# Kernel tuning notes

Measured on AMD Instinct MI355X. Metric: run time of the kernel, lower is better.

The kernel has to match this reference:

```python
"""One inference step (DEPTH trunk layers) of a hybrid chunk-causal streaming encoder with parallel head groups.

Per layer (pre-RMSNorm, adaLN shift/scale/gate from the per-sequence conditioning c, plain residual adds):
  x += 1/2 * gate1 * SwiGLU_1(mod(rmsnorm(x)))                      (macaron half-step FFN)
  h  = mod(rmsnorm(x)); z = h @ w_in  (one combined input projection, columns split among head groups)
       group A (512 wide, 4 heads): HGRN2 gated linear recurrence with state expansion (per-token causal, chunkwise form)
       group B (512 wide, 8 q heads / 2 kv heads): sliding-window (128 = 2 chunks) GQA with per-head sinks and ALiBi, banded chunk blocks
  x += gate2 * concat(A, B) @ w_out
  x += 1/2 * gate3 * SwiGLU_2(mod(rmsnorm(x)))
final RMSNorm.

Inputs:
  x_prompt (BATCH, SEQ, D_MODEL), x_sample (DEC_BATCH, DEC_SEQ, D_MODEL)
  state_hgrn (DEPTH, DEC_BATCH, HG_HEADS, HG_DK, HG_DV)
  cache_k, cache_v (DEPTH, DEC_BATCH, min(WINDOW, PAST_LEN), SW_KV, SW_HD)   newest rows of the window
  c_prompt (BATCH, D_MODEL), c_sample (DEC_BATCH, D_MODEL)
  weights (see setup_inputs)
Returns the tuple:
  y_prompt (BATCH, SEQ, D_MODEL), y_sample (DEC_BATCH, DEC_SEQ, D_MODEL),
  new_state_hgrn_prompt (DEPTH, BATCH, HG_HEADS, HG_DK, HG_DV),
  new_cache_k_prompt, new_cache_v_prompt (DEPTH, BATCH, WINDOW, SW_KV, SW_HD),
  new_state_hgrn_sample (DEPTH, DEC_BATCH, HG_HEADS, HG_DK, HG_DV),
  new_cache_k_sample, new_cache_v_sample (DEPTH, DEC_BATCH, WINDOW, SW_KV, SW_HD)
"""
import jax, jax.numpy as jnp
from jax import lax

D_MODEL = 1024
BATCH = 16
SEQ = 4096
DEPTH = 1
DEC_BATCH = 32
DEC_SEQ = 64
PAST_LEN = 2048

CHUNK = 64
D_HG = 512
HG_HEADS = 4
HG_DK = 128
HG_DV = 128
D_SW = 512
SW_HEADS = 8
SW_KV = 2
SW_GROUP = SW_HEADS // SW_KV
SW_HD = 64
WINDOW = 128
N_WIN = WINDOW // CHUNK
D_FF = 2816
D_IN = 4 * D_HG + (SW_HEADS + 2 * SW_KV) * SW_HD
N_MOD = 9
EPS = 1e-6


def rmsnorm(x, g):
    xf = x.astype(jnp.float32)
    y = xf * lax.rsqrt(jnp.mean(xf * xf, axis=-1, keepdims=True) + EPS)
    return (y * g.astype(jnp.float32)).astype(x.dtype)


def adaln(c, w, b):
    m = jax.nn.silu(c) @ w + b
    return jnp.split(m[:, None, :], N_MOD, axis=-1)


def modulate(x, g, shift, scale):
    return rmsnorm(x, g) * (1.0 + scale) + shift


def swiglu(h, w_up, w_down):
    gate, up = jnp.split(h @ w_up, 2, axis=-1)
    return (jax.nn.silu(gate) * up) @ w_down


def hgrn_lower_bound(lb_logits, layer):
    p = jax.nn.softmax(lb_logits.astype(jnp.float32), axis=0)
    return jnp.cumsum(p, axis=0)[layer]


def alibi_slopes():
    return jnp.exp2(-8.0 * jnp.arange(1, SW_HEADS + 1, dtype=jnp.float32) / SW_HEADS)


def in_projection(h, w_in, lb):
    lead = h.shape[:-1]
    o1 = 4 * D_HG
    o2 = o1 + SW_HEADS * SW_HD
    o3 = o2 + SW_KV * SW_HD
    q, f, i, og, sq, sk, sv = jnp.split(h @ w_in, [D_HG, 2 * D_HG, 3 * D_HG, o1, o2, o3], axis=-1)
    forget = lb + (1.0 - lb) * jax.nn.sigmoid(f.astype(jnp.float32))
    heads = lambda t, d: t.reshape(*lead, -1, d)
    hq = heads(jax.nn.silu(q.astype(jnp.float32)), HG_DK)
    hk = heads(1.0 - forget, HG_DK)
    hg = heads(jnp.log(forget), HG_DK)
    hv = heads(i.astype(jnp.float32), HG_DV)
    return hq, hk, hv, hg, heads(og, HG_DV), heads(sq, SW_HD), heads(sk, SW_HD), heads(sv, SW_HD)


def hgrn_chunk(S, q, k, v, g):
    L = q.shape[2]
    b = jnp.cumsum(g, axis=2)
    inter = jnp.einsum('bhtk,bhkv->bhtv', q * jnp.exp(b), S)
    causal = jnp.tril(jnp.ones((L, L), dtype=bool))
    diff = b[:, :, :, None, :] - b[:, :, None, :, :]
    decay = jnp.exp(jnp.where(causal[:, :, None], diff, -jnp.inf))
    A = jnp.einsum('bhtk,bhsk,bhtsk->bhts', q, k, decay)
    o = inter + jnp.einsum('bhts,bhsv->bhtv', A, v)
    b_last = b[:, :, -1:, :]
    S_new = jnp.exp(b_last[:, :, 0, :])[..., None] * S + jnp.einsum('bhsk,bhsv->bhkv', k * jnp.exp(b_last - b), v)
    return S_new, o


def hgrn_prompt(q, k, v, g):
    B, S_len = q.shape[:2]
    nc = S_len // CHUNK
    blocks = lambda t: t.reshape(B, nc, CHUNK, HG_HEADS, t.shape[-1]).transpose(1, 0, 3, 2, 4)
    S0 = jnp.zeros((B, HG_HEADS, HG_DK, HG_DV), jnp.float32)
    S_fin, o = lax.scan(lambda S, inp: hgrn_chunk(S, *inp), S0, (blocks(q), blocks(k), blocks(v), blocks(g)))
    o = o.transpose(1, 0, 3, 2, 4).reshape(B, S_len, HG_HEADS, HG_DV)
    return o, S_fin


def hgrn_readout(o, og, g_norm):
    y = rmsnorm(o, g_norm) * jax.nn.silu(og.astype(jnp.float32))
    return y.reshape(*o.shape[:-2], D_HG)


def sink_attention(q, k, v, q_pos, k_pos, k_valid, sinks):
    B, N, Lq = q.shape[:3]
    qg = q.reshape(B, N, Lq, SW_KV, SW_GROUP, SW_HD)
    s = jnp.einsum('bnqhgd,bnshd->bnhgqs', qg, k).astype(jnp.float32) * (SW_HD ** -0.5)
    slopes = alibi_slopes().reshape(SW_KV, SW_GROUP)
    dist = jnp.abs(q_pos[:, :, None] - k_pos[:, None, :]).astype(jnp.float32)
    s = s - slopes[None, None, :, :, None, None] * dist[None, :, None, None, :, :]
    s = jnp.where(k_valid[None, :, None, None, None, :], s, -jnp.inf)
    sink = sinks.astype(jnp.float32).reshape(SW_KV, SW_GROUP)[None, None, :, :, None, None]
    m = jnp.maximum(jnp.max(s, axis=-1, keepdims=True), sink)
    p = jnp.exp(s - m)
    p = p / (jnp.sum(p, axis=-1, keepdims=True) + jnp.exp(sink - m))
    o = jnp.einsum('bnhgqs,bnshd->bnqhgd', p.astype(v.dtype), v)
    return o.reshape(B, N, Lq, SW_HEADS * SW_HD)


def band_blocks(t):
    B, S_len = t.shape[:2]
    nc = S_len // CHUNK
    tp = jnp.pad(t, ((0, 0), (WINDOW, 0), (0, 0), (0, 0))).reshape(B, nc + N_WIN, CHUNK, SW_KV, SW_HD)
    return jnp.concatenate([tp[:, j:j + nc] for j in range(N_WIN + 1)], axis=2)


def mixer_prompt(h, w_in, lb, g_hgrn, sinks, w_out):
    B, S_len, _ = h.shape
    nc = S_len // CHUNK
    hq, hk, hv, hg, og, sq, sk, sv = in_projection(h, w_in, lb)
    o_hg, S_fin = hgrn_prompt(hq, hk, hv, hg)
    y_hg = hgrn_readout(o_hg, og, g_hgrn)
    q_pos = jnp.arange(nc)[:, None] * CHUNK + jnp.arange(CHUNK)[None, :]
    k_pos = jnp.arange(nc)[:, None] * CHUNK - WINDOW + jnp.arange((N_WIN + 1) * CHUNK)[None, :]
    y_sw = sink_attention(sq.reshape(B, nc, CHUNK, SW_HEADS, SW_HD), band_blocks(sk), band_blocks(sv),
                          q_pos, k_pos, k_pos >= 0, sinks).reshape(B, S_len, D_SW)
    out = jnp.concatenate([y_hg.astype(h.dtype), y_sw.astype(h.dtype)], axis=-1) @ w_out
    return out, S_fin, sk[:, -WINDOW:], sv[:, -WINDOW:]


def mixer_sample(h, S0, k_cache, v_cache, w_in, lb, g_hgrn, sinks, w_out):
    B, L, _ = h.shape
    hq, hk, hv, hg, og, sq, sk, sv = in_projection(h, w_in, lb)
    tr = lambda t: t.transpose(0, 2, 1, 3)
    S_new, o = hgrn_chunk(S0.astype(jnp.float32), tr(hq), tr(hk), tr(hv), tr(hg))
    y_hg = hgrn_readout(tr(o), og, g_hgrn)
    n_cache = k_cache.shape[1]
    k_all = jnp.concatenate([k_cache.astype(sk.dtype), sk], axis=1)
    v_all = jnp.concatenate([v_cache.astype(sv.dtype), sv], axis=1)
    q_pos = (n_cache + jnp.arange(L))[None, :]
    k_pos = jnp.arange(n_cache + L)[None, :]
    y_sw = sink_attention(sq.reshape(B, 1, L, SW_HEADS, SW_HD), k_all[:, None], v_all[:, None],
                          q_pos, k_pos, k_pos >= 0, sinks).reshape(B, L, D_SW)
    out = jnp.concatenate([y_hg.astype(h.dtype), y_sw.astype(h.dtype)], axis=-1) @ w_out
    return out, S_new, k_all[:, -WINDOW:], v_all[:, -WINDOW:]


def block(x, c, mix, w_ada, b_ada, g_ffn1, w_up1, w_down1, g_mix, g_ffn2, w_up2, w_down2):
    sh1, sc1, gt1, sh2, sc2, gt2, sh3, sc3, gt3 = adaln(c, w_ada, b_ada)
    x = x + 0.5 * gt1 * swiglu(modulate(x, g_ffn1, sh1, sc1), w_up1, w_down1)
    m, S_new, k_new, v_new = mix(modulate(x, g_mix, sh2, sc2))
    x = x + gt2 * m
    x = x + 0.5 * gt3 * swiglu(modulate(x, g_ffn2, sh3, sc3), w_up2, w_down2)
    return x, S_new, k_new, v_new


def setup_inputs(seed: int = 0) -> dict:
    key = jax.random.key(seed)
    ks = jax.random.split(key, 24)
    nrm = lambda k, shape, s=1.0: jax.random.normal(k, shape, jnp.float32) * s
    n_win = min(WINDOW, PAST_LEN)
    return {
        'x_prompt': nrm(ks[0], (BATCH, SEQ, D_MODEL)),
        'x_sample': nrm(ks[1], (DEC_BATCH, DEC_SEQ, D_MODEL)),
        'state_hgrn': nrm(ks[2], (DEPTH, DEC_BATCH, HG_HEADS, HG_DK, HG_DV), 0.5),
        'cache_k': nrm(ks[3], (DEPTH, DEC_BATCH, n_win, SW_KV, SW_HD)),
        'cache_v': nrm(ks[4], (DEPTH, DEC_BATCH, n_win, SW_KV, SW_HD)),
        'c_prompt': nrm(ks[5], (BATCH, D_MODEL)),
        'c_sample': nrm(ks[6], (DEC_BATCH, D_MODEL)),
        'w_ada': nrm(ks[7], (DEPTH, D_MODEL, N_MOD * D_MODEL), D_MODEL ** -0.5),
        'b_ada': nrm(ks[8], (DEPTH, N_MOD * D_MODEL), 0.01),
        'g_ffn1': 1.0 + nrm(ks[9], (DEPTH, D_MODEL), 0.02),
        'w_up1': nrm(ks[10], (DEPTH, D_MODEL, 2 * D_FF), D_MODEL ** -0.5),
        'w_down1': nrm(ks[11], (DEPTH, D_FF, D_MODEL), D_FF ** -0.5),
        'g_mix': 1.0 + nrm(ks[12], (DEPTH, D_MODEL), 0.02),
        'w_in': nrm(ks[13], (DEPTH, D_MODEL, D_IN), D_MODEL ** -0.5),
        'lb_logits': nrm(ks[14], (DEPTH + 1, D_HG), 0.1),
        'g_hgrn': 1.0 + nrm(ks[15], (DEPTH, HG_DV), 0.02),
        'sinks': nrm(ks[16], (DEPTH, SW_HEADS), 0.5),
        'w_out': nrm(ks[17], (DEPTH, D_MODEL, D_MODEL), D_MODEL ** -0.5),
        'g_ffn2': 1.0 + nrm(ks[18], (DEPTH, D_MODEL), 0.02),
        'w_up2': nrm(ks[19], (DEPTH, D_MODEL, 2 * D_FF), D_MODEL ** -0.5),
        'w_down2': nrm(ks[20], (DEPTH, D_FF, D_MODEL), D_FF ** -0.5),
        'g_final': 1.0 + nrm(ks[21], (D_MODEL,), 0.02),
    }


def reference(x_prompt, x_sample, state_hgrn, cache_k, cache_v, c_prompt, c_sample,
              w_ada, b_ada, g_ffn1, w_up1, w_down1, g_mix, w_in, lb_logits, g_hgrn, sinks,
              w_out, g_ffn2, w_up2, w_down2, g_final):
    xp, xs = x_prompt, x_sample
    sp_list, kp_list, vp_list, ss_list, ks_list, vs_list = [], [], [], [], [], []
    for l in range(DEPTH):
        lb = hgrn_lower_bound(lb_logits, l)
        ffn = (w_ada[l], b_ada[l], g_ffn1[l], w_up1[l], w_down1[l], g_mix[l], g_ffn2[l], w_up2[l], w_down2[l])
        mix_p = lambda h: mixer_prompt(h, w_in[l], lb, g_hgrn[l], sinks[l], w_out[l])
        mix_s = lambda h: mixer_sample(h, state_hgrn[l], cache_k[l], cache_v[l], w_in[l], lb, g_hgrn[l], sinks[l], w_out[l])
        xp, sp, kp, vp = block(xp, c_prompt, mix_p, *ffn)
        xs, ss, kss, vss = block(xs, c_sample, mix_s, *ffn)
        sp_list.append(sp); kp_list.append(kp); vp_list.append(vp)
        ss_list.append(ss); ks_list.append(kss); vs_list.append(vss)
    y_prompt = rmsnorm(xp, g_final)
    y_sample = rmsnorm(xs, g_final)
    new_state_hgrn_prompt = jnp.stack(sp_list)
    new_cache_k_prompt = jnp.stack(kp_list)
    new_cache_v_prompt = jnp.stack(vp_list)
    new_state_hgrn_sample = jnp.stack(ss_list)
    new_cache_k_sample = jnp.stack(ks_list)
    new_cache_v_sample = jnp.stack(vs_list)
    return (y_prompt, y_sample, new_state_hgrn_prompt, new_cache_k_prompt, new_cache_v_prompt, new_state_hgrn_sample, new_cache_k_sample, new_cache_v_sample)
```

## Files before the change

### kernel.hip

```cpp
#include <hip/hip_runtime.h>
#include <hip/hip_cooperative_groups.h>
#include <cstdio>
namespace cg = cooperative_groups;

#ifndef MK_LAUNCHES
#define MK_LAUNCHES 1
#endif

#define LAS __attribute__((address_space(3)))
typedef unsigned short bf16_t;
typedef short bf16x8 __attribute__((ext_vector_type(8)));
typedef float f32x4 __attribute__((ext_vector_type(4)));
typedef unsigned u32x4 __attribute__((ext_vector_type(4)));
typedef unsigned u32x2 __attribute__((ext_vector_type(2)));

constexpr int TP = 65536, TS = 2048, T = TP + TS, DM = 1024, DFF = 2816, DIN = 2816, NB = 48, NMOD = 9216;
constexpr int LDS_BYTES = 131072 + 8192;
constexpr int NPHASE = 11;

constexpr size_t O_Y = 0, O_STP = (size_t)T * DM, O_CKP = O_STP + 16 * 4 * 16384, O_CVP = O_CKP + 16 * 16384, O_STS = O_CVP + 16 * 16384,
                 O_CKS = O_STS + 32 * 4 * 16384, O_CVS = O_CKS + 32 * 16384;
constexpr size_t W_UP1 = 0, W_DN1 = W_UP1 + (size_t)2 * DFF * DM * 2, W_IN = W_DN1 + (size_t)DM * DFF * 2, W_OUT = W_IN + (size_t)DIN * DM * 2,
                 W_UP2 = W_OUT + (size_t)DM * DM * 2, W_DN2 = W_UP2 + (size_t)2 * DFF * DM * 2, W_MOD = W_DN2 + (size_t)DM * DFF * 2,
                 W_ZERO = W_MOD + (size_t)NB * NMOD * 4, W_H = W_ZERO + 65536, W_BIG = W_H + (size_t)T * DM * 2;
constexpr size_t Z_Q = 0, Z_K = Z_Q + (size_t)T * 512 * 2, Z_V = Z_K + (size_t)T * 512 * 2, Z_OG = Z_V + (size_t)T * 512 * 2, Z_SQ = Z_OG + (size_t)T * 512 * 2,
                 Z_G = Z_SQ + (size_t)T * 512 * 2, Z_SK = Z_G + (size_t)T * 512 * 4, Z_SV = Z_SK + (size_t)T * 128 * 2, Z_END = Z_SV + (size_t)T * 128 * 2;
constexpr size_t W_SSEG = W_BIG + Z_END, W_DSEG = W_SSEG + (size_t)64 * 4 * 16384 * 4, W_HB2 = W_DSEG + (size_t)64 * 4 * 128 * 4, W_SSQ = W_HB2 + (size_t)T * DM * 2  , W_SHWI = W_SSQ + (size_t)2 * T * 4  ,
                 W_SHWU = W_SHWI + (size_t)256 * DIN * 4  , W_ASH = W_SHWU + (size_t)256 * 2 * DFF * 4  , WS_NEED = W_ASH + (size_t)2 * 256 * DM * 2;

struct Params {
    const float *x_p, *x_s, *state, *cache_k, *cache_v, *c_p, *c_s, *w_ada, *b_ada, *g_ffn1, *w_up1, *w_down1, *g_mix, *w_in, *lb_logits, *g_hgrn, *sinks, *w_out,
        *g_ffn2, *w_up2, *w_down2, *g_final;
    float* out;
    unsigned char* ws;
    int ph_lo, ph_hi;
};

typedef float f32x2 __attribute__((ext_vector_type(2)));
typedef __bf16 bf16x2_t __attribute__((ext_vector_type(2)));
__device__ __forceinline__ unsigned cvt_pk_bf16(float lo, float hi) { const f32x2 v = {lo, hi}; return __builtin_bit_cast(unsigned, __builtin_convertvector(v, bf16x2_t)); }
__device__ __forceinline__ float bf_lo(unsigned w) { return __uint_as_float(w << 16); }
__device__ __forceinline__ float bf_hi(unsigned w) { return __uint_as_float(w & 0xffff0000u); }
__device__ __forceinline__ float bf2f(bf16_t b) { return __uint_as_float(((unsigned)b) << 16); }
__device__ __forceinline__ float fsilu(float v) { return v * __builtin_amdgcn_rcpf(1.0f + __expf(-v)); }
__device__ __forceinline__ int batch_of_row(int row) { return row < TP ? (row >> 12) : 16 + ((row - TP) >> 6); }

namespace pg8 {
constexpr int BM = 256, BK = 64, HALF = 128, HTB = HALF * BK * 2, STAGE_BYTES = 8 * HTB, NXCD = 8, WGM = 8;
__device__ __forceinline__ int lds_byte(int r, int c) { const int st = (r >> 4) * 2 + (c >> 5), rr = r & 15, cc = c & 31, ob = rr * 64 + cc * 2; return st * 1024 + (ob ^ (((ob >> 9) & 1) << 5)); }
__device__ __forceinline__ void stage_rc(int b, int& R, int& C) { const int st = b / 1024, sb = b % 1024, swz = sb ^ (((sb >> 9) & 1) << 5); R = (st >> 1) * 16 + swz / 64; C = (st & 1) * 32 + (swz % 64) / 2; }
__device__ __forceinline__ int perm32(int rho) { const int n = rho >> 4, i = rho & 15; return 8 * (i >> 2) + 4 * n + (i & 3); }
struct Unit { int pm, pn; };
struct Gemm { const bf16_t* A; const bf16_t* Bt; int M, N, K; };
struct StaticOrder {
    int nM, nN, nwg, G, c;
    __device__ void init(int M, int N, int G_, int c_) { nM = M / BM; nN = N / BM; nwg = nM * nN; G = G_; c = c_; }
    __device__ bool next(int i, Unit& u) const {
        const long L = (long)i * G + c; if (L >= nwg) return false;
        int wgid = (int)L; { const int q = nwg / NXCD, r = nwg % NXCD, xcd = wgid % NXCD, off = wgid / NXCD; wgid = (xcd < r ? xcd * (q + 1) : r * (q + 1) + (xcd - r) * q) + off; }
        const int nig = WGM * nN, gid = wgid / nig, fm = gid * WGM, gsz = (nM - fm) < WGM ? (nM - fm) : WGM;
        u.pm = fm + ((wgid % nig) % gsz); u.pn = (wgid % nig) / gsz; return true;
    }
};

template <class Epi>
__device__ __forceinline__ void gemm_phase(LAS unsigned char* lds, const Gemm g, const StaticOrder& S, const Epi& E) {
    const int tid = threadIdx.x, wid = __builtin_amdgcn_readfirstlane(tid >> 6), lane = tid & 63, wr = wid >> 2, wc = wid & 3, fr = lane & 15, fq = lane >> 4;
    const int K = g.K, nt = K / BK;
    unsigned voffA[2], voffB[2];
#pragma unroll
    for (int i = 0; i < 2; ++i) { int R, C; stage_rc(tid * 16 + i * 8192, R, C); const int Rb = Epi::PERM ? ((R & ~31) + perm32(R & 31)) : R;
        voffA[i] = (unsigned)(R * K + C) * 2u; voffB[i] = (unsigned)(Rb * K + C) * 2u; }
    const size_t kstep = (size_t)(BK * 2);
    const size_t hstep = (size_t)HALF * K * 2;
    const size_t tstep = 2 * hstep;
    const unsigned ldsw = (unsigned)wid * 1024u;
    const int aoff = lds_byte(wr * 64 + fr, fq * 8), boff = lds_byte(wc * 32 + fr, fq * 8);
#define PG8_SA(b, h) (((b) * 2 + (h)) * HTB)
#define PG8_SB(b, h) ((4 + (b) * 2 + (h)) * HTB)
#define PG8_STAGE(bufoff, gbase, voff) do { _Pragma("unroll") for (int _i = 0; _i < 2; ++_i) \
        __builtin_amdgcn_global_load_lds((const unsigned*)((const char*)(gbase) + (voff)[_i]), (LAS unsigned*)(lds + (bufoff) + ldsw + _i * 8192), 16, 0, 0); } while (0)
#define PG8_LDA(dst, b, h) do { _Pragma("unroll") for (int m = 0; m < 4; ++m) _Pragma("unroll") for (int k = 0; k < 2; ++k) dst[m][k] = *(const LAS bf16x8*)(lds + PG8_SA(b, h) + aoff + m * 2048 + k * 1024); } while (0)
#define PG8_LDB(dst, b, h) do { _Pragma("unroll") for (int n = 0; n < 2; ++n) _Pragma("unroll") for (int k = 0; k < 2; ++k) dst[n][k] = *(const LAS bf16x8*)(lds + PG8_SB(b, h) + boff + n * 2048 + k * 1024); } while (0)
#define PG8_MMA(ai, bj, At, Bt) do { __builtin_amdgcn_s_setprio(1); _Pragma("unroll") for (int m = 0; m < 4; ++m) _Pragma("unroll") for (int n = 0; n < 2; ++n) _Pragma("unroll") for (int k = 0; k < 2; ++k) \
        acc[ai][bj][m][n] = __builtin_amdgcn_mfma_f32_16x16x32_bf16(Bt[n][k], At[m][k], acc[ai][bj][m][n], 0, 0, 0); __builtin_amdgcn_s_setprio(0); } while (0)
#define PG8_WAIT_V(n) asm volatile("s_waitcnt vmcnt(" #n ")" ::: "memory")
#define PG8_WAIT_L(n) asm volatile("s_waitcnt lgkmcnt(" #n ")" ::: "memory")
#define PG8_BAR __builtin_amdgcn_s_barrier()
#define PG8_SCHED __builtin_amdgcn_sched_barrier(0)
    Unit cur, nxt; int ui = 0;
    if (!S.next(0, cur)) return;
    f32x4 acc[2][2][4][2];
#pragma unroll
    for (int a = 0; a < 2; ++a)
#pragma unroll
        for (int b = 0; b < 2; ++b)
#pragma unroll
            for (int m = 0; m < 4; ++m)
#pragma unroll
                for (int n = 0; n < 2; ++n) acc[a][b][m][n] = (f32x4){0.f, 0.f, 0.f, 0.f};
    bf16x8 At[4][2], B0[2][2], B1[2][2];
    const char* cA = (const char*)g.A + (size_t)cur.pm * tstep; const char* cB = (const char*)g.Bt + (size_t)cur.pn * tstep;
    PG8_STAGE(PG8_SB(0, 0), cB, voffB); PG8_STAGE(PG8_SA(0, 0), cA, voffA); PG8_STAGE(PG8_SB(0, 1), cB + hstep, voffB); PG8_STAGE(PG8_SA(0, 1), cA + hstep, voffA);
    if (wr == 1) PG8_BAR;
    PG8_WAIT_V(4); PG8_BAR;
    PG8_STAGE(PG8_SB(1, 0), cB + kstep, voffB); PG8_STAGE(PG8_SA(1, 0), cA + kstep, voffA); PG8_STAGE(PG8_SB(1, 1), cB + hstep + kstep, voffB);
    PG8_WAIT_V(6); PG8_BAR;
    for (;;) {
        const bool has_next = S.next(ui + 1, nxt);
        const char* nA = has_next ? (const char*)g.A + (size_t)nxt.pm * tstep : cA; const char* nB = has_next ? (const char*)g.Bt + (size_t)nxt.pn * tstep : cB;
        for (int t = 0; t < nt; t += 2) {
            const bool last = (t == nt - 2);
            const char* a1 = cA + (size_t)(t + 1) * kstep;
            const char* a2 = last ? nA : cA + (size_t)(t + 2) * kstep; const char* b2 = last ? nB : cB + (size_t)(t + 2) * kstep;
            const char* a3 = a2 + kstep; const char* b3 = b2 + kstep;
            PG8_LDB(B0, 0, 0); PG8_SCHED; PG8_LDA(At, 0, 0); PG8_STAGE(PG8_SA(1, 1), a1 + hstep, voffA);
            PG8_WAIT_L(8); PG8_BAR; PG8_WAIT_L(0); PG8_MMA(0, 0, At, B0); PG8_BAR; PG8_SCHED;
            PG8_LDB(B1, 0, 1); PG8_STAGE(PG8_SB(0, 0), b2, voffB);
            PG8_BAR; PG8_WAIT_L(0); PG8_MMA(0, 1, At, B1); PG8_BAR;
            PG8_LDA(At, 0, 1); PG8_STAGE(PG8_SA(0, 0), a2, voffA);
            PG8_BAR; PG8_WAIT_L(0); PG8_MMA(1, 0, At, B0); PG8_BAR; PG8_SCHED;
            PG8_STAGE(PG8_SB(0, 1), b2 + hstep, voffB);
            PG8_WAIT_V(6); PG8_BAR; PG8_MMA(1, 1, At, B1); PG8_BAR;
            PG8_LDB(B0, 1, 0); PG8_SCHED; PG8_LDA(At, 1, 0); PG8_STAGE(PG8_SA(0, 1), a2 + hstep, voffA);
            PG8_WAIT_L(8); PG8_BAR; PG8_WAIT_L(0); PG8_MMA(0, 0, At, B0); PG8_BAR; PG8_SCHED;
            PG8_LDB(B1, 1, 1); PG8_STAGE(PG8_SB(1, 0), b3, voffB);
            PG8_BAR; PG8_WAIT_L(0); PG8_MMA(0, 1, At, B1); PG8_BAR;
            PG8_LDA(At, 1, 1); PG8_STAGE(PG8_SA(1, 0), a3, voffA);
            PG8_BAR; PG8_WAIT_L(0); PG8_MMA(1, 0, At, B0); PG8_BAR; PG8_SCHED;
            PG8_STAGE(PG8_SB(1, 1), b3 + hstep, voffB);
            PG8_WAIT_V(6); PG8_BAR; PG8_MMA(1, 1, At, B1); PG8_BAR;
        }
        E(acc, cur, wr, wc, fr, fq);
        if (!has_next) break;
#pragma unroll
        for (int a = 0; a < 2; ++a)
#pragma unroll
            for (int b = 0; b < 2; ++b)
#pragma unroll
                for (int m = 0; m < 4; ++m)
#pragma unroll
                    for (int n = 0; n < 2; ++n) acc[a][b][m][n] = (f32x4){0.f, 0.f, 0.f, 0.f};
        cur = nxt; cA = nA; cB = nB; ++ui;
    }
    PG8_WAIT_V(0);
    if (wr == 0) PG8_BAR;
    PG8_BAR;
#undef PG8_SA
#undef PG8_SB
#undef PG8_STAGE
#undef PG8_LDA
#undef PG8_LDB
#undef PG8_MMA
#undef PG8_WAIT_V
#undef PG8_WAIT_L
#undef PG8_BAR
#undef PG8_SCHED
}
}
using pg8::Unit;

struct EpiSwiglu {
    static constexpr bool PERM = true;
    bf16_t* H; const float* ssq; const float* shw;
    __device__ __forceinline__ void operator()(const f32x4 (&acc)[2][2][4][2], const Unit& u, int wr, int wc, int fr, int fq) const {
        const int row0 = u.pm * 256 + wr * 64 + fr, col0 = u.pn * 128 + wc * 32 + 8 * fq;
#pragma unroll
        for (int ai = 0; ai < 2; ++ai) {
            f32x4 sg[2], su[2];
            if (ssq) {
                const int b = u.pm < 256 ? (u.pm >> 4) : 16 + (u.pm - 256) * 4 + ai * 2 + wr;
                const float* sp = shw + (size_t)b * (2 * DFF) + u.pn * 256 + wc * 32 + 8 * fq;
                sg[0] = *(const f32x4*)sp; sg[1] = *(const f32x4*)(sp + 4); su[0] = *(const f32x4*)(sp + 128); su[1] = *(const f32x4*)(sp + 132);
            }
#pragma unroll
            for (int m = 0; m < 4; ++m) {
                const int row = row0 + ai * 128 + m * 16;
                bf16_t* rowp = H + (size_t)row * DFF + col0;
                const float r = ssq ? rsqrtf(ssq[row] * (1.0f / DM) + 1e-6f) : 1.0f;
                float v[8];
#pragma unroll
                for (int n = 0; n < 2; ++n)
#pragma unroll
                    for (int j = 0; j < 4; ++j) {
                        float g = acc[ai][0][m][n][j], uu = acc[ai][1][m][n][j];
                        if (ssq) { g = g * r + sg[n][j]; uu = uu * r + su[n][j]; }
                        v[n * 4 + j] = fsilu(g) * uu;
                    }
                u32x4 w; w.x = cvt_pk_bf16(v[0], v[1]); w.y = cvt_pk_bf16(v[2], v[3]); w.z = cvt_pk_bf16(v[4], v[5]); w.w = cvt_pk_bf16(v[6], v[7]);
                *(u32x4*)rowp = w;
            }
        }
    }
};
struct EpiPlainF32 {
    static constexpr bool PERM = false;
    float* C; int ldc;
    __device__ __forceinline__ void operator()(const f32x4 (&acc)[2][2][4][2], const Unit& u, int wr, int wc, int fr, int fq) const {
        const int col0 = u.pn * 256 + wc * 32 + 4 * fq;
#pragma unroll
        for (int ai = 0; ai < 2; ++ai)
#pragma unroll
            for (int m = 0; m < 4; ++m) {
                float* op = C + (size_t)(u.pm * 256 + ai * 128 + wr * 64 + m * 16 + fr) * ldc + col0;
#pragma unroll
                for (int bj = 0; bj < 2; ++bj)
#pragma unroll
                    for (int n = 0; n < 2; ++n) *(f32x4*)(op + bj * 128 + n * 16) = acc[ai][bj][m][n];
            }
    }
};
struct EpiResid {
    static constexpr bool PERM = false;
    const float* xa; const float* xb; float* out; const float* gate;
    bf16_t* an; const float* gn; const float* scn; float* ssq;
    float coef; int pad_;
    __device__ __forceinline__ void operator()(const f32x4 (&acc)[2][2][4][2], const Unit& u, int wr, int wc, int fr, int fq) const {
        const int col0 = u.pn * 256 + wc * 32 + 4 * fq;
        const float* const xa = this->xa; const float* const xb = this->xb; float* const out = this->out; const float* const gate = this->gate; const float coef = this->coef;
        bf16_t* const an = this->an; const float* const gn = this->gn; const float* const scn = this->scn; float* const ssq = this->ssq;
#pragma unroll
        for (int ai = 0; ai < 2; ++ai) {
            const int b = u.pm < 256 ? (u.pm >> 4) : 16 + (u.pm - 256) * 4 + ai * 2 + wr;
            const float* gp = gate + (size_t)b * NMOD + col0;
            f32x4 gv[2][2], gs[2][2];
#pragma unroll
            for (int bj = 0; bj < 2; ++bj)
#pragma unroll
                for (int n = 0; n < 2; ++n) {
                    gv[bj][n] = *(const f32x4*)(gp + bj * 128 + n * 16) * coef;
                    if (an) gs[bj][n] = *(const f32x4*)(gn + col0 + bj * 128 + n * 16) * (*(const f32x4*)(scn + (size_t)b * NMOD + col0 + bj * 128 + n * 16) + 1.0f);
                }
#pragma unroll
            for (int mh = 0; mh < 2; ++mh) {
                f32x4 xv[2][2][2];
#pragma unroll
                for (int mi = 0; mi < 2; ++mi) {
                    const int row = u.pm * 256 + ai * 128 + wr * 64 + (2 * mh + mi) * 16 + fr;
                    const float* bp = (row < TP ? xa + (size_t)row * DM : xb + (size_t)(row - TP) * DM) + col0;
#pragma unroll
                    for (int bj = 0; bj < 2; ++bj)
#pragma unroll
                        for (int n = 0; n < 2; ++n) xv[mi][bj][n] = *(const f32x4*)(bp + bj * 128 + n * 16);
                }
#pragma unroll
                for (int mi = 0; mi < 2; ++mi) {
                    const int m = 2 * mh + mi;
                    const int row = u.pm * 256 + ai * 128 + wr * 64 + m * 16 + fr;
                    float* op = out + (size_t)row * DM + col0;
                    float sq = 0.f;
#pragma unroll
                    for (int bj = 0; bj < 2; ++bj)
#pragma unroll
                        for (int n = 0; n < 2; ++n) {
                            const f32x4 x = xv[mi][bj][n] + gv[bj][n] * acc[ai][bj][m][n];
                            *(f32x4*)(op + bj * 128 + n * 16) = x;
                            if (an) {
                                sq += x[0] * x[0] + x[1] * x[1] + x[2] * x[2] + x[3] * x[3];
                                const f32x4 y = x * gs[bj][n];
                                u32x2 w; w.x = cvt_pk_bf16(y[0], y[1]); w.y = cvt_pk_bf16(y[2], y[3]);
                                *(u32x2*)(an + (size_t)row * DM + col0 + bj * 128 + n * 16) = w;
                            }
                        }
                    if (an) { sq += __shfl_xor(sq, 16); sq += __shfl_xor(sq, 32); if (fq == 0) __hip_atomic_fetch_add(ssq + row, sq, __ATOMIC_RELAXED, __HIP_MEMORY_SCOPE_AGENT); }
                }
            }
        }
    }
};
struct EpiInproj {
    static constexpr bool PERM = true;
    unsigned char* big; const float* lbl; float* out; const float* ssq; const float* shw;
    __device__ __forceinline__ void store8(bf16_t* p, const f32x4& a, const f32x4& b) const {
        u32x4 w; w.x = cvt_pk_bf16(a[0], a[1]); w.y = cvt_pk_bf16(a[2], a[3]); w.z = cvt_pk_bf16(b[0], b[1]); w.w = cvt_pk_bf16(b[2], b[3]); *(u32x4*)p = w;
    }
    __device__ __forceinline__ void operator()(const f32x4 (&acc_)[2][2][4][2], const Unit& u, int wr, int wc, int fr, int fq) const {
        const int row0 = u.pm * 256 + wr * 64 + fr, cw = wc * 32 + 8 * fq;
        const int pn = u.pn;
        f32x4 acc[2][2][4][2];
#pragma unroll
        for (int ai = 0; ai < 2; ++ai) {
            const int b = u.pm < 256 ? (u.pm >> 4) : 16 + (u.pm - 256) * 4 + ai * 2 + wr;
            const float* sp = shw + (size_t)b * DIN + pn * 256 + cw;
            f32x4 sh[2][2];
#pragma unroll
            for (int bj = 0; bj < 2; ++bj) { sh[bj][0] = *(const f32x4*)(sp + bj * 128); sh[bj][1] = *(const f32x4*)(sp + bj * 128 + 4); }
#pragma unroll
            for (int m = 0; m < 4; ++m) {
                const float r = rsqrtf(ssq[row0 + ai * 128 + m * 16] * (1.0f / DM) + 1e-6f);
#pragma unroll
                for (int bj = 0; bj < 2; ++bj)
#pragma unroll
                    for (int n = 0; n < 2; ++n) acc[ai][bj][m][n] = acc_[ai][bj][m][n] * r + sh[bj][n];
            }
        }
        if (pn == 2 || pn == 3) {
            bf16_t* zk = (bf16_t*)(big + Z_K); float* zg = (float*)(big + Z_G);
#pragma unroll
            for (int bj = 0; bj < 2; ++bj) {
                const int cc = (pn - 2) * 256 + bj * 128 + cw;
                float lb[8];
#pragma unroll
                for (int j = 0; j < 8; ++j) lb[j] = 1.0f / (1.0f + __expf(lbl[512 + cc + j] - lbl[cc + j]));
#pragma unroll
                for (int ai = 0; ai < 2; ++ai)
#pragma unroll
                    for (int m = 0; m < 4; ++m) {
                        const size_t row = (size_t)(row0 + ai * 128 + m * 16);
                        f32x4 kk[2], gg[2];
#pragma unroll
                        for (int n = 0; n < 2; ++n)
#pragma unroll
                            for (int j = 0; j < 4; ++j) {
                                const float f = acc[ai][bj][m][n][j], l = lb[n * 4 + j];
                                const float e = __expf(-f), sg = __builtin_amdgcn_rcpf(1.0f + e);
                                const float forget = l + (1.0f - l) * sg;
                                kk[n][j] = (1.0f - l) * (1.0f - sg);
                                gg[n][j] = __logf(forget);
                            }
                        store8(zk + row * 512 + cc, kk[0], kk[1]);
                        *(f32x4*)(zg + row * 512 + cc) = gg[0]; *(f32x4*)(zg + row * 512 + cc + 4) = gg[1];
                    }
            }
        } else if (pn == 10) {
#pragma unroll
            for (int bj = 0; bj < 2; ++bj) {
                bf16_t* z = (bf16_t*)(big + (bj ? Z_SV : Z_SK));
#pragma unroll
                for (int ai = 0; ai < 2; ++ai) {
                    float* cp = nullptr;
                    if (u.pm < 256) { if ((u.pm & 15) == 15 && ai == 1) cp = out + (bj ? O_CVP : O_CKP) + (size_t)(u.pm >> 4) * 16384 + (size_t)(wr * 64) * 128; }
                    else cp = out + (bj ? O_CVS : O_CKS) + (size_t)((u.pm - 256) * 4 + ai * 2 + wr) * 16384 + (size_t)64 * 128;
#pragma unroll
                    for (int m = 0; m < 4; ++m) {
                        const size_t row = (size_t)(row0 + ai * 128 + m * 16);
                        store8(z + row * 128 + cw, acc[ai][bj][m][0], acc[ai][bj][m][1]);
                        if (cp) { float* q = cp + (size_t)(m * 16 + fr) * 128 + cw; *(f32x4*)q = acc[ai][bj][m][0]; *(f32x4*)(q + 4) = acc[ai][bj][m][1]; }
                    }
                }
            }
        } else {
            const bool isq = pn < 2 || pn == 6 || pn == 7;
            const size_t zoff = pn < 2 ? Z_Q : (pn < 6 ? Z_V : (pn < 8 ? Z_OG : Z_SQ));
            const int cbase = (pn & 1) * 256;
            bf16_t* z = (bf16_t*)(big + zoff);
#pragma unroll
            for (int bj = 0; bj < 2; ++bj)
#pragma unroll
                for (int ai = 0; ai < 2; ++ai)
#pragma unroll
                    for (int m = 0; m < 4; ++m) {
                        const size_t row = (size_t)(row0 + ai * 128 + m * 16);
                        f32x4 a = acc[ai][bj][m][0], b = acc[ai][bj][m][1];
                        if (isq) {
#pragma unroll
                            for (int j = 0; j < 4; ++j) { a[j] = fsilu(a[j]); b[j] = fsilu(b[j]); }
                        }
                        store8(z + row * 512 + cbase + bj * 128 + cw, a, b);
                    }
        }
    }
};

__device__ __forceinline__ void cvt_tile(const float* src, bf16_t* dst, int K, int N, int mode, int tile, LAS float* tl) {
    const int tid = threadIdx.x;
    const int ntn = N >> 6, tk = tile / ntn, tn = tile - tk * ntn, k0 = tk * 64, n0 = tn * 64;
#pragma unroll
    for (int i = 0; i < 2; ++i) {
        const int r = (tid >> 4) + 32 * i, c4 = (tid & 15) * 4;
        const f32x4 v = *(const f32x4*)(src + (size_t)(k0 + r) * N + n0 + c4);
        tl[r * 65 + c4 + 0] = v[0]; tl[r * 65 + c4 + 1] = v[1]; tl[r * 65 + c4 + 2] = v[2]; tl[r * 65 + c4 + 3] = v[3];
    }
    __syncthreads();
    const int n = tid >> 3, kq = tid & 7;
    float v[8];
#pragma unroll
    for (int j = 0; j < 8; ++j) v[j] = tl[(kq * 8 + j) * 65 + n];
    int nd = n0 + n;
    if (mode == 1) { if (nd < DFF) nd = 256 * (nd >> 7) + (nd & 127); else { const int uu = nd - DFF; nd = 256 * (uu >> 7) + 128 + (uu & 127); } }
    u32x4 w; w.x = cvt_pk_bf16(v[0], v[1]); w.y = cvt_pk_bf16(v[2], v[3]); w.z = cvt_pk_bf16(v[4], v[5]); w.w = cvt_pk_bf16(v[6], v[7]);
    *(u32x4*)(dst + (size_t)nd * K + k0 + kq * 8) = w;
    __syncthreads();
}

__device__ __forceinline__ void adaln_strip(const Params& p, int strip, LAS unsigned char* lds) {
    LAS float* sc = (LAS float*)lds;
    const int tid = threadIdx.x, col = tid & 63, kg = tid >> 6;
    float acc[NB];
#pragma unroll
    for (int b = 0; b < NB; ++b) acc[b] = 0.f;
    for (int ch = 0; ch < 4; ++ch) {
        __syncthreads();
        for (int e = tid; e < NB * 256; e += 512) {
            const int b = e >> 8, kk = e & 255;
            const float c = b < 16 ? p.c_p[b * DM + ch * 256 + kk] : p.c_s[(b - 16) * DM + ch * 256 + kk];
            sc[kk * NB + b] = c / (1.0f + expf(-c));
        }
        __syncthreads();
        for (int kk = 0; kk < 32; ++kk) {
            const int kl = kg * 32 + kk, k = ch * 256 + kl;
            const float w = p.w_ada[(size_t)k * NMOD + strip * 64 + col];
            const LAS f32x4* s4 = (const LAS f32x4*)(sc + kl * NB);
#pragma unroll
            for (int b4 = 0; b4 < NB / 4; ++b4) { const f32x4 s = s4[b4]; acc[4 * b4] += s[0] * w; acc[4 * b4 + 1] += s[1] * w; acc[4 * b4 + 2] += s[2] * w; acc[4 * b4 + 3] += s[3] * w; }
        }
    }
    __syncthreads();
    LAS float* red = (LAS float*)lds;
#pragma unroll
    for (int b = 0; b < NB; ++b) red[(kg * NB + b) * 64 + col] = acc[b];
    __syncthreads();
    float* mod = (float*)(p.ws + W_MOD);
    for (int e = tid; e < NB * 64; e += 512) {
        const int b = e >> 6, c = e & 63;
        float s = 0.f;
#pragma unroll
        for (int g = 0; g < 8; ++g) s += red[(g * NB + b) * 64 + c];
        mod[(size_t)b * NMOD + strip * 64 + c] = s + p.b_ada[strip * 64 + c];
    }
    __syncthreads();
}

__device__ __forceinline__ void phase0(const Params& p, LAS unsigned char* lds) {
    if (blockIdx.x < 144) adaln_strip(p, blockIdx.x, lds);
    {
        const size_t n4 = (size_t)32 * 64 * 128 / 4;
        for (size_t i = (size_t)blockIdx.x * 512 + threadIdx.x; i < 2 * n4; i += (size_t)gridDim.x * 512) {
            const int which = i >= n4; const size_t j = which ? i - n4 : i;
            const size_t sb = j / 2048, r = j % 2048;
            const f32x4 v = *(const f32x4*)((which ? p.cache_v : p.cache_k) + sb * 16384 + 8192 + r * 4);
            *(f32x4*)(p.out + (which ? O_CVS : O_CKS) + sb * 16384 + r * 4) = v;
        }
    }
    for (int i = blockIdx.x * 512 + threadIdx.x; i < 16384; i += gridDim.x * 512) ((float*)(p.ws + W_ZERO))[i] = 0.f;
    for (int i = blockIdx.x * 512 + threadIdx.x; i < 2 * T; i += gridDim.x * 512) ((float*)(p.ws + W_SSQ))[i] = 0.f;
    LAS float* tl = (LAS float*)lds;
    for (int t = blockIdx.x; t < 5184; t += gridDim.x) {
        if (t < 1408) cvt_tile(p.w_up1, (bf16_t*)(p.ws + W_UP1), DM, 2 * DFF, 1, t, tl);
        else if (t < 2112) cvt_tile(p.w_down1, (bf16_t*)(p.ws + W_DN1), DFF, DM, 0, t - 1408, tl);
        else if (t < 2816) cvt_tile(p.w_in, (bf16_t*)(p.ws + W_IN), DM, DIN, 0, t - 2112, tl);
        else if (t < 3072) cvt_tile(p.w_out, (bf16_t*)(p.ws + W_OUT), DM, DM, 0, t - 2816, tl);
        else if (t < 4480) cvt_tile(p.w_up2, (bf16_t*)(p.ws + W_UP2), DM, 2 * DFF, 1, t - 3072, tl);
        else cvt_tile(p.w_down2, (bf16_t*)(p.ws + W_DN2), DFF, DM, 0, t - 4480, tl);
    }
}

__device__ __forceinline__ float wave_sum(float v) {
#pragma unroll
    for (int o = 32; o > 0; o >>= 1) v += __shfl_xor(v, o);
    return v;
}
__device__ __forceinline__ void norm_mod_row(const f32x4 (&v)[4], const float* gvec, const float* mrow, int shift_idx, int scale_idx, bf16_t* hrow, int lane) {
    float ss = 0.f;
#pragma unroll
    for (int i = 0; i < 4; ++i) ss += v[i][0] * v[i][0] + v[i][1] * v[i][1] + v[i][2] * v[i][2] + v[i][3] * v[i][3];
    ss = wave_sum(ss);
    const float rstd = rsqrtf(ss * (1.0f / DM) + 1e-6f);
#pragma unroll
    for (int i = 0; i < 2; ++i) {
        const int c0 = i * 512 + lane * 8;
        float y[8];
#pragma unroll
        for (int q = 0; q < 2; ++q) {
            const f32x4 g = *(const f32x4*)(gvec + c0 + 4 * q), sc = *(const f32x4*)(mrow + scale_idx * DM + c0 + 4 * q), sh = *(const f32x4*)(mrow + shift_idx * DM + c0 + 4 * q);
#pragma unroll
            for (int j = 0; j < 4; ++j) y[4 * q + j] = v[2 * i + q][j] * rstd * g[j] * (1.0f + sc[j]) + sh[j];
        }
        u32x4 w; w.x = cvt_pk_bf16(y[0], y[1]); w.y = cvt_pk_bf16(y[2], y[3]); w.z = cvt_pk_bf16(y[4], y[5]); w.w = cvt_pk_bf16(y[6], y[7]);
        *(u32x4*)(hrow + c0) = w;
    }
}
__device__ __forceinline__ void norm_mod_phase(const float* xa, const float* xb, const float* gvec, const float* mod, int shift_idx, int scale_idx, bf16_t* h) {
    const int wid = threadIdx.x >> 6, lane = threadIdx.x & 63, stride = gridDim.x * 8;
    for (int row = blockIdx.x * 8 + wid; row < T; row += 2 * stride) {
        const int row2 = row + stride; const bool has2 = row2 < T; const int r2 = has2 ? row2 : row;
        const float* s1 = row < TP ? xa + (size_t)row * DM : xb + (size_t)(row - TP) * DM;
        const float* s2 = r2 < TP ? xa + (size_t)r2 * DM : xb + (size_t)(r2 - TP) * DM;
        f32x4 v1[4], v2[4];
#pragma unroll
        for (int i = 0; i < 2; ++i) { v1[2 * i] = *(const f32x4*)(s1 + i * 512 + lane * 8); v1[2 * i + 1] = *(const f32x4*)(s1 + i * 512 + lane * 8 + 4); }
#pragma unroll
        for (int i = 0; i < 2; ++i) { v2[2 * i] = *(const f32x4*)(s2 + i * 512 + lane * 8); v2[2 * i + 1] = *(const f32x4*)(s2 + i * 512 + lane * 8 + 4); }
        norm_mod_row(v1, gvec, mod + (size_t)batch_of_row(row) * NMOD, shift_idx, scale_idx, h + (size_t)row * DM, lane);
        if (has2) norm_mod_row(v2, gvec, mod + (size_t)batch_of_row(r2) * NMOD, shift_idx, scale_idx, h + (size_t)r2 * DM, lane);
    }
}
__device__ __forceinline__ void final_norm_phase(float* x, const float* gvec) {
    const int wid = threadIdx.x >> 6, lane = threadIdx.x & 63, stride = gridDim.x * 8;
    for (int row = blockIdx.x * 8 + wid; row < T; row += 2 * stride) {
        const int row2 = row + stride; const bool has2 = row2 < T; const int r2 = has2 ? row2 : row;
        float* s1 = x + (size_t)row * DM; float* s2 = x + (size_t)r2 * DM;
        f32x4 v1[4], v2[4];
#pragma unroll
        for (int i = 0; i < 4; ++i) v1[i] = *(const f32x4*)(s1 + i * 256 + lane * 4);
#pragma unroll
        for (int i = 0; i < 4; ++i) v2[i] = *(const f32x4*)(s2 + i * 256 + lane * 4);
        float ss1 = 0.f, ss2 = 0.f;
#pragma unroll
        for (int i = 0; i < 4; ++i) { ss1 += v1[i][0] * v1[i][0] + v1[i][1] * v1[i][1] + v1[i][2] * v1[i][2] + v1[i][3] * v1[i][3]; ss2 += v2[i][0] * v2[i][0] + v2[i][1] * v2[i][1] + v2[i][2] * v2[i][2] + v2[i][3] * v2[i][3]; }
        ss1 = wave_sum(ss1); ss2 = wave_sum(ss2);
        const float r1 = rsqrtf(ss1 * (1.0f / DM) + 1e-6f), r2s = rsqrtf(ss2 * (1.0f / DM) + 1e-6f);
#pragma unroll
        for (int i = 0; i < 4; ++i) { const f32x4 g = *(const f32x4*)(gvec + i * 256 + lane * 4); *(f32x4*)(s1 + i * 256 + lane * 4) = v1[i] * r1 * g; if (has2) *(f32x4*)(s2 + i * 256 + lane * 4) = v2[i] * r2s * g; }
    }
}

constexpr int HG_QS = 0, HG_KS = 17408, HG_KT = 34816, HG_VT = 53248, HG_AS = 71680, HG_ST = 80896, HG_DEC = 115712, HG_TOT = 116224, HG_SSQ = 118272;
__device__ __forceinline__ f32x4 mfma16(bf16x8 a, bf16x8 b, f32x4 c) { return __builtin_amdgcn_mfma_f32_16x16x32_bf16(a, b, c, 0, 0, 0); }

__device__ __forceinline__ void hgrn_unit(const Params& p, int row0, int nc, int h, const float* S0, float* Sout, int mode, float* Dout, LAS unsigned char* lds) {
    unsigned char* big = p.ws + W_BIG;
    bf16_t* zq = (bf16_t*)(big + Z_Q); const bf16_t* zk = (const bf16_t*)(big + Z_K); const bf16_t* zv = (const bf16_t*)(big + Z_V);
    const bf16_t* zog = (const bf16_t*)(big + Z_OG); float* zg = (float*)(big + Z_G);
    bf16_t* ymix = (bf16_t*)(p.ws + W_H);
    LAS bf16_t* Qs = (LAS bf16_t*)(lds + HG_QS); LAS bf16_t* Ks = (LAS bf16_t*)(lds + HG_KS); LAS bf16_t* Kt = (LAS bf16_t*)(lds + HG_KT);
    LAS bf16_t* Vt = (LAS bf16_t*)(lds + HG_VT); LAS bf16_t* As = (LAS bf16_t*)(lds + HG_AS); LAS bf16_t* St = (LAS bf16_t*)(lds + HG_ST);
    LAS float* dec = (LAS float*)(lds + HG_DEC); LAS float* tot = (LAS float*)(lds + HG_TOT); LAS float* ssq = (LAS float*)(lds + HG_SSQ);
    const int tid = threadIdx.x, wid = __builtin_amdgcn_readfirstlane(tid >> 6), lane = tid & 63, fr = lane & 15, fq = lane >> 4;
    const int sg = wid >> 1, kc0 = (wid & 1) << 6, kcol = kc0 + lane;
    const int ttile = wid & 3, half = wid >> 2;
    const int vs = lane, v8 = wid;
    const unsigned lo_e = (unsigned)lane, lo_v = (unsigned)lane * 512u;

    __syncthreads();
    f32x4 Sacc[8];
#pragma unroll
    for (int vt = 0; vt < 8; ++vt) {
        {
            const float* sp = S0 + (size_t)(16 * wid) * 128 + 16 * vt;
            const unsigned so = (unsigned)fq * 512u + fr;
            Sacc[vt] = (f32x4){sp[so], sp[so + 128], sp[so + 256], sp[so + 384]};
        }
        u32x2 w; w.x = cvt_pk_bf16(Sacc[vt][0], Sacc[vt][1]); w.y = cvt_pk_bf16(Sacc[vt][2], Sacc[vt][3]);
        *(LAS u32x2*)(St + (16 * vt + fr) * 136 + 16 * wid + 4 * fq) = w;
    }
    float gg[16]; bf16_t qq[16], kk[16]; u32x4 vv[2];
    {
        const size_t ub = ((size_t)row0 + 16 * sg) * 512 + h * 128 + kc0;
        const float* gp = zg + ub; const bf16_t* qp = zq + ub; const bf16_t* kp = zk + ub;
#pragma unroll
        for (int i = 0; i < 16; ++i) { gg[i] = gp[i * 512 + lo_e]; qq[i] = qp[i * 512 + lo_e]; kk[i] = kp[i * 512 + lo_e]; }
        const bf16_t* vp = zv + (size_t)row0 * 512 + h * 128 + v8 * 8;
#pragma unroll
        for (int i = 0; i < 2; ++i) vv[i] = *(const u32x4*)(vp + i * 64 + lo_v);
    }
    float ecum = 1.0f;
    for (int c = 0; c < nc; ++c) {
        const size_t rowc = (size_t)row0 + (size_t)c * 64;
#pragma unroll
        for (int i = 1; i < 16; ++i) gg[i] += gg[i - 1];
        tot[sg * 128 + kcol] = gg[15];
        __syncthreads();
        {
            const float t0 = tot[kcol], t1 = tot[128 + kcol], t2 = tot[256 + kcol], t3 = tot[384 + kcol];
            const float off = (sg > 0 ? t0 : 0.f) + (sg > 1 ? t1 : 0.f) + (sg > 2 ? t2 : 0.f);
            const float blast = (t0 + t1) + (t2 + t3);
            const float edec = __expf(blast);
            if (sg == 0) dec[kcol] = edec;
            unsigned kt[8];
#pragma unroll
            for (int i = 0; i < 16; i += 2) {
                float kt2[2];
#pragma unroll
                for (int j = 0; j < 2; ++j) {
                    const float bb = off + gg[i + j];
                    const float eb = __expf(bb), einv = __expf(-bb);
                    const float qf = bf2f(qq[i + j]) * eb, kh = bf2f(kk[i + j]) * einv;
                    kt2[j] = kh * edec;
                    const int s = 16 * sg + i + j;
                    Qs[s * 136 + kcol] = (bf16_t)(cvt_pk_bf16(qf, 0.f) & 0xffffu);
                    Ks[s * 136 + kcol] = (bf16_t)(cvt_pk_bf16(kh, 0.f) & 0xffffu);
                    if (mode) (zq + (rowc + 16 * sg) * 512 + h * 128 + kc0)[(i + j) * 512 + lo_e] = (bf16_t)(cvt_pk_bf16(qf * ecum, 0.f) & 0xffffu);
                }
                kt[i >> 1] = cvt_pk_bf16(kt2[0], kt2[1]);
            }
            ecum *= edec;
            *(LAS u32x4*)(Kt + kcol * 72 + 16 * sg) = (u32x4){kt[0], kt[1], kt[2], kt[3]};
            *(LAS u32x4*)(Kt + kcol * 72 + 16 * sg + 8) = (u32x4){kt[4], kt[5], kt[6], kt[7]};
#pragma unroll
            for (int i = 0; i < 2; ++i) {
                const int vb = (v8 + 8 * i) * 8;
#pragma unroll
                for (int j = 0; j < 4; ++j) { const unsigned w = vv[i][j]; Vt[(vb + 2 * j) * 72 + vs] = (bf16_t)(w & 0xffffu); Vt[(vb + 2 * j + 1) * 72 + vs] = (bf16_t)(w >> 16); }
            }
        }
        {
            const size_t rown = (size_t)row0 + (size_t)(c + 1 < nc ? c + 1 : c) * 64;
            const size_t ub = (rown + 16 * sg) * 512 + h * 128 + kc0;
            const float* gp = zg + ub; const bf16_t* qp = zq + ub; const bf16_t* kp = zk + ub;
#pragma unroll
            for (int i = 0; i < 16; ++i) { gg[i] = gp[i * 512 + lo_e]; qq[i] = qp[i * 512 + lo_e]; kk[i] = kp[i * 512 + lo_e]; }
            const bf16_t* vp = zv + rown * 512 + h * 128 + v8 * 8;
#pragma unroll
            for (int i = 0; i < 2; ++i) vv[i] = *(const u32x4*)(vp + i * 64 + lo_v);
        }
        u32x2 og[4];
        const int trow = 16 * ttile + fr;
        {
            const bf16_t* ogp = zog + (rowc + 16 * ttile) * 512 + h * 128 + 64 * half;
            const unsigned lo_o = (unsigned)fr * 512u + 4u * fq;
#pragma unroll
            for (int i = 0; i < 4; ++i) og[i] = *(const u32x2*)(ogp + 16 * i + lo_o);
        }
        __syncthreads();
        bf16x8 Qf[4];
#pragma unroll
        for (int k4 = 0; k4 < 4; ++k4) Qf[k4] = *(const LAS bf16x8*)(Qs + trow * 136 + 32 * k4 + 8 * fq);
#pragma unroll
        for (int si = 0; si < 2; ++si) {
            const int st = 2 * half + si;
            f32x4 a = (f32x4){0.f, 0.f, 0.f, 0.f};
            if (st <= ttile) {
#pragma unroll
                for (int k4 = 0; k4 < 4; ++k4) { const bf16x8 Kf = *(const LAS bf16x8*)(Ks + (16 * st + fr) * 136 + 32 * k4 + 8 * fq); a = mfma16(Kf, Qf[k4], a); }
#pragma unroll
                for (int r = 0; r < 4; ++r) a[r] = (16 * st + 4 * fq + r <= trow) ? a[r] : 0.f;
            }
            u32x2 w; w.x = cvt_pk_bf16(a[0], a[1]); w.y = cvt_pk_bf16(a[2], a[3]);
            *(LAS u32x2*)(As + trow * 72 + 16 * st + 4 * fq) = w;
        }
        __syncthreads();
        f32x4 Oacc[4];
        {
            bf16x8 Af[2];
#pragma unroll
            for (int k2 = 0; k2 < 2; ++k2) Af[k2] = *(const LAS bf16x8*)(As + trow * 72 + 32 * k2 + 8 * fq);
            float sq = 0.f;
#pragma unroll
            for (int i = 0; i < 4; ++i) {
                const int vrow = 16 * (4 * half + i) + fr;
                f32x4 a = (f32x4){0.f, 0.f, 0.f, 0.f};
#pragma unroll
                for (int k2 = 0; k2 < 2; ++k2) { const bf16x8 Vf = *(const LAS bf16x8*)(Vt + vrow * 72 + 32 * k2 + 8 * fq); a = mfma16(Vf, Af[k2], a); }
#pragma unroll
                for (int k4 = 0; k4 < 4; ++k4) { const bf16x8 Sf = *(const LAS bf16x8*)(St + vrow * 136 + 32 * k4 + 8 * fq); a = mfma16(Sf, Qf[k4], a); }
                Oacc[i] = a;
                sq += a[0] * a[0] + a[1] * a[1] + a[2] * a[2] + a[3] * a[3];
            }
            sq += __shfl_xor(sq, 16); sq += __shfl_xor(sq, 32);
            if (fq == 0) ssq[trow * 2 + half] = sq;
            const f32x4 dk = *(const LAS f32x4*)(dec + 16 * wid + 4 * fq);
            bf16x8 Ktf[2];
#pragma unroll
            for (int k2 = 0; k2 < 2; ++k2) Ktf[k2] = *(const LAS bf16x8*)(Kt + (16 * wid + fr) * 72 + 32 * k2 + 8 * fq);
#pragma unroll
            for (int vt = 0; vt < 8; ++vt) {
                f32x4 s = Sacc[vt] * dk;
#pragma unroll
                for (int k2 = 0; k2 < 2; ++k2) { const bf16x8 Vf = *(const LAS bf16x8*)(Vt + (16 * vt + fr) * 72 + 32 * k2 + 8 * fq); s = mfma16(Ktf[k2], Vf, s); }
                Sacc[vt] = s;
            }
        }
        __syncthreads();
#pragma unroll
        for (int vt = 0; vt < 8; ++vt) {
            u32x2 w; w.x = cvt_pk_bf16(Sacc[vt][0], Sacc[vt][1]); w.y = cvt_pk_bf16(Sacc[vt][2], Sacc[vt][3]);
            *(LAS u32x2*)(St + (16 * vt + fr) * 136 + 16 * wid + 4 * fq) = w;
        }
        if (mode == 0) {
            const float tots = ssq[trow * 2] + ssq[trow * 2 + 1];
            const float r = rsqrtf(tots * (1.0f / 128.0f) + 1e-6f);
#pragma unroll
            for (int i = 0; i < 4; ++i) {
                const f32x4 gn = *(const f32x4*)(p.g_hgrn + 16 * (4 * half + i) + 4 * fq);
                const float o0 = Oacc[i][0] * r * gn[0] * bf_lo(og[i].x), o1 = Oacc[i][1] * r * gn[1] * bf_hi(og[i].x);
                const float o2 = Oacc[i][2] * r * gn[2] * bf_lo(og[i].y), o3 = Oacc[i][3] * r * gn[3] * bf_hi(og[i].y);
                u32x2 w; w.x = cvt_pk_bf16(o0, o1); w.y = cvt_pk_bf16(o2, o3);
                *(u32x2*)(ymix + (rowc + 16 * ttile) * DM + h * 128 + 64 * half + 16 * i + ((unsigned)fr * 1024u + 4u * fq)) = w;
            }
        } else {
#pragma unroll
            for (int i = 0; i < 4; ++i) *(f32x4*)(zg + (rowc + 16 * ttile) * 512 + h * 128 + 64 * half + 16 * i + ((unsigned)fr * 512u + 4u * fq)) = Oacc[i];
        }
    }
#pragma unroll
    for (int vt = 0; vt < 8; ++vt)
#pragma unroll
        for (int r = 0; r < 4; ++r) Sout[(size_t)(16 * wid + 4 * fq + r) * 128 + 16 * vt + fr] = Sacc[vt][r];
    if (Dout && sg == 0) Dout[kcol] = ecum;
    __syncthreads();
}

__device__ __forceinline__ void hgrn_fix_unit(const Params& p, int bh, int seg, LAS unsigned char* lds) {
    const unsigned char* big = p.ws + W_BIG;
    const bf16_t* zq = (const bf16_t*)(big + Z_Q); const bf16_t* zog = (const bf16_t*)(big + Z_OG); const float* zg = (const float*)(big + Z_G);
    const float* sseg = (const float*)(p.ws + W_SSEG) + (size_t)bh * 4 * 16384; const float* dseg = (const float*)(p.ws + W_DSEG) + (size_t)bh * 4 * 128;
    bf16_t* ymix = (bf16_t*)(p.ws + W_H);
    LAS bf16_t* St = (LAS bf16_t*)(lds + HG_ST); LAS float* ssq = (LAS float*)(lds + HG_SSQ);
    const int tid = threadIdx.x, wid = __builtin_amdgcn_readfirstlane(tid >> 6), lane = tid & 63, fr = lane & 15, fq = lane >> 4;
    const int ttile = wid & 3, half = wid >> 2, trow = 16 * ttile + fr, h = bh & 3;
    const size_t row0 = (size_t)(bh >> 2) * 4096 + (size_t)seg * 1024;
    __syncthreads();
    {
        f32x4 S[8];
        const unsigned so = (unsigned)fq * 512u + fr;
#pragma unroll
        for (int vt = 0; vt < 8; ++vt) { const float* sp = sseg + (size_t)(16 * wid) * 128 + 16 * vt; S[vt] = (f32x4){sp[so], sp[so + 128], sp[so + 256], sp[so + 384]}; }
        for (int j = 1; j <= seg; ++j) {
            if (j == seg && seg != 3) break;
            const f32x4 d = *(const f32x4*)(dseg + j * 128 + 16 * wid + 4 * fq);
            if (j == seg) {
                float* so_ = p.out + O_STP + (size_t)bh * 16384;
#pragma unroll
                for (int vt = 0; vt < 8; ++vt) { const float* sp = sseg + (size_t)j * 16384 + (size_t)(16 * wid) * 128 + 16 * vt; float* op = so_ + (size_t)(16 * wid) * 128 + 16 * vt;
                    op[so] = d[0] * S[vt][0] + sp[so]; op[so + 128] = d[1] * S[vt][1] + sp[so + 128]; op[so + 256] = d[2] * S[vt][2] + sp[so + 256]; op[so + 384] = d[3] * S[vt][3] + sp[so + 384]; }
            } else {
#pragma unroll
                for (int vt = 0; vt < 8; ++vt) { const float* sp = sseg + (size_t)j * 16384 + (size_t)(16 * wid) * 128 + 16 * vt;
                    S[vt] = (f32x4){d[0] * S[vt][0] + sp[so], d[1] * S[vt][1] + sp[so + 128], d[2] * S[vt][2] + sp[so + 256], d[3] * S[vt][3] + sp[so + 384]}; }
            }
        }
#pragma unroll
        for (int vt = 0; vt < 8; ++vt) { u32x2 w; w.x = cvt_pk_bf16(S[vt][0], S[vt][1]); w.y = cvt_pk_bf16(S[vt][2], S[vt][3]); *(LAS u32x2*)(St + (16 * vt + fr) * 136 + 16 * wid + 4 * fq) = w; }
    }
    __syncthreads();
    bf16x8 Sf[4][4];
#pragma unroll
    for (int i = 0; i < 4; ++i)
#pragma unroll
        for (int k4 = 0; k4 < 4; ++k4) Sf[i][k4] = *(const LAS bf16x8*)(St + (16 * (4 * half + i) + fr) * 136 + 32 * k4 + 8 * fq);
    f32x4 gn[4];
#pragma unroll
    for (int i = 0; i < 4; ++i) gn[i] = *(const f32x4*)(p.g_hgrn + 16 * (4 * half + i) + 4 * fq);
    const unsigned lo_q = (unsigned)fr * 512u + 8u * fq, lo_o = (unsigned)fr * 512u + 4u * fq;
    for (int c = 0; c < 16; ++c) {
        const size_t rowt = row0 + (size_t)c * 64 + 16 * ttile;
        bf16x8 Qf[4]; f32x4 acc[4]; u32x2 og[4];
#pragma unroll
        for (int k4 = 0; k4 < 4; ++k4) Qf[k4] = *(const bf16x8*)(zq + rowt * 512 + h * 128 + 32 * k4 + lo_q);
#pragma unroll
        for (int i = 0; i < 4; ++i) { acc[i] = *(const f32x4*)(zg + rowt * 512 + h * 128 + 64 * half + 16 * i + lo_o); og[i] = *(const u32x2*)(zog + rowt * 512 + h * 128 + 64 * half + 16 * i + lo_o); }
        float sq = 0.f;
#pragma unroll
        for (int i = 0; i < 4; ++i) {
#pragma unroll
            for (int k4 = 0; k4 < 4; ++k4) acc[i] = mfma16(Sf[i][k4], Qf[k4], acc[i]);
            sq += acc[i][0] * acc[i][0] + acc[i][1] * acc[i][1] + acc[i][2] * acc[i][2] + acc[i][3] * acc[i][3];
        }
        sq += __shfl_xor(sq, 16); sq += __shfl_xor(sq, 32);
        LAS float* sp = ssq + (c & 1) * 128;
        if (fq == 0) sp[trow * 2 + half] = sq;
        __syncthreads();
        const float r = rsqrtf((sp[trow * 2] + sp[trow * 2 + 1]) * (1.0f / 128.0f) + 1e-6f);
#pragma unroll
        for (int i = 0; i < 4; ++i) {
            const float o0 = acc[i][0] * r * gn[i][0] * bf_lo(og[i].x), o1 = acc[i][1] * r * gn[i][1] * bf_hi(og[i].x);
            const float o2 = acc[i][2] * r * gn[i][2] * bf_lo(og[i].y), o3 = acc[i][3] * r * gn[i][3] * bf_hi(og[i].y);
            u32x2 w; w.x = cvt_pk_bf16(o0, o1); w.y = cvt_pk_bf16(o2, o3);
            *(u32x2*)(ymix + rowt * DM + h * 128 + 64 * half + 16 * i + ((unsigned)fr * 1024u + 4u * fq)) = w;
        }
    }
    __syncthreads();
}

constexpr int AT_KS = 0, AT_VT = 27648;
__device__ __forceinline__ void attn_unit(const Params& p, int a, LAS unsigned char* lds) {
    const unsigned char* big = p.ws + W_BIG;
    const bf16_t* zsq = (const bf16_t*)(big + Z_SQ); const bf16_t* zsk = (const bf16_t*)(big + Z_SK); const bf16_t* zsv = (const bf16_t*)(big + Z_SV);
    bf16_t* ymix = (bf16_t*)(p.ws + W_H);
    LAS bf16_t* Ks = (LAS bf16_t*)(lds + AT_KS); LAS bf16_t* Vt = (LAS bf16_t*)(lds + AT_VT);
    const int tid = threadIdx.x, wid = tid >> 6, lane = tid & 63, fr = lane & 15, fq = lane >> 4;
    int kvh, jb0; size_t row0; bool sample; int sb = 0, bb = 0, cc = 0;
    if (a < 2048) { bb = a >> 7; cc = (a >> 1) & 63; kvh = a & 1; row0 = (size_t)bb * 4096 + (size_t)cc * 64; jb0 = cc >= 2 ? 0 : 2 - cc; sample = false; }
    else { const int s2 = a - 2048; sb = s2 >> 1; kvh = s2 & 1; row0 = (size_t)TP + (size_t)sb * 64; jb0 = 0; sample = true; }
    __syncthreads();
    for (int jb = jb0; jb < 3; ++jb) {
        const int ks = tid >> 3, kd8 = tid & 7;
        const int vsx = tid & 63, vd8 = tid >> 6;
        u32x4 kw, vw;
        if (sample && jb < 2) {
            const float* kp = p.cache_k + ((size_t)(sb * 128 + jb * 64 + ks) * 2 + kvh) * 64 + kd8 * 8;
            const float* vp = p.cache_v + ((size_t)(sb * 128 + jb * 64 + vsx) * 2 + kvh) * 64 + vd8 * 8;
            const f32x4 k0 = *(const f32x4*)kp, k1 = *(const f32x4*)(kp + 4), v0 = *(const f32x4*)vp, v1 = *(const f32x4*)(vp + 4);
            kw = (u32x4){cvt_pk_bf16(k0[0], k0[1]), cvt_pk_bf16(k0[2], k0[3]), cvt_pk_bf16(k1[0], k1[1]), cvt_pk_bf16(k1[2], k1[3])};
            vw = (u32x4){cvt_pk_bf16(v0[0], v0[1]), cvt_pk_bf16(v0[2], v0[3]), cvt_pk_bf16(v1[0], v1[1]), cvt_pk_bf16(v1[2], v1[3])};
        } else {
            const size_t kr = sample ? row0 : row0 - 128 + (size_t)jb * 64;
            kw = *(const u32x4*)(zsk + (kr + ks) * 128 + kvh * 64 + kd8 * 8);
            vw = *(const u32x4*)(zsv + (kr + vsx) * 128 + kvh * 64 + vd8 * 8);
        }
        *(LAS u32x4*)(Ks + (jb * 64 + ks) * 72 + kd8 * 8) = kw;
#pragma unroll
        for (int j = 0; j < 4; ++j) { const unsigned w = vw[j]; Vt[(vd8 * 8 + 2 * j) * 200 + jb * 64 + vsx] = (bf16_t)(w & 0xffffu); Vt[(vd8 * 8 + 2 * j + 1) * 200 + jb * 64 + vsx] = (bf16_t)(w >> 16); }
    }
    __syncthreads();
#pragma unroll 1
    for (int task = wid; task < 16; task += 8) {
        const int gi = task >> 2, tt = task & 3, hh = kvh * 4 + gi;
        const int t = 16 * tt + fr;
        const float slope = exp2f(-(float)(hh + 1)), sink = p.sinks[hh];
        bf16x8 Qf[2];
#pragma unroll
        for (int kd = 0; kd < 2; ++kd) Qf[kd] = *(const bf16x8*)(zsq + (row0 + t) * 512 + hh * 64 + 32 * kd + 8 * fq);
        f32x4 sc[12];
        float mx = sink;
#pragma unroll
        for (int tile = 0; tile < 12; ++tile) {
            if (tile >= 4 * jb0) {
                f32x4 acc = (f32x4){0.f, 0.f, 0.f, 0.f};
#pragma unroll
                for (int kd = 0; kd < 2; ++kd) { const bf16x8 Kf = *(const LAS bf16x8*)(Ks + (16 * tile + fr) * 72 + 32 * kd + 8 * fq); acc = mfma16(Kf, Qf[kd], acc); }
#pragma unroll
                for (int r = 0; r < 4; ++r) {
                    const int s = 16 * tile + 4 * fq + r;
                    const float d = fabsf((float)(t + 128 - s));
                    acc[r] = acc[r] * 0.125f - slope * d;
                    mx = fmaxf(mx, acc[r]);
                }
                sc[tile] = acc;
            } else sc[tile] = (f32x4){-INFINITY, -INFINITY, -INFINITY, -INFINITY};
        }
        mx = fmaxf(mx, __shfl_xor(mx, 16)); mx = fmaxf(mx, __shfl_xor(mx, 32));
        float l = 0.f;
#pragma unroll
        for (int tile = 0; tile < 12; ++tile)
#pragma unroll
            for (int r = 0; r < 4; ++r) { const float e = __expf(sc[tile][r] - mx); sc[tile][r] = e; l += e; }
        l += __shfl_xor(l, 16); l += __shfl_xor(l, 32);
        l += __expf(sink - mx);
        const float rl = 1.0f / l;
        f32x4 o[4];
#pragma unroll
        for (int dt = 0; dt < 4; ++dt) o[dt] = (f32x4){0.f, 0.f, 0.f, 0.f};
#pragma unroll
        for (int k6 = 0; k6 < 6; ++k6) {
            if (k6 >= 2 * jb0) {
                union { u32x4 u; bf16x8 b; } pf;
                pf.u = (u32x4){cvt_pk_bf16(sc[2 * k6][0], sc[2 * k6][1]), cvt_pk_bf16(sc[2 * k6][2], sc[2 * k6][3]), cvt_pk_bf16(sc[2 * k6 + 1][0], sc[2 * k6 + 1][1]), cvt_pk_bf16(sc[2 * k6 + 1][2], sc[2 * k6 + 1][3])};
#pragma unroll
                for (int dt = 0; dt < 4; ++dt) {
                    union { u32x4 u; bf16x8 b; } vf;
                    const u32x2 lo = *(const LAS u32x2*)(Vt + (16 * dt + fr) * 200 + 32 * k6 + 4 * fq), hi = *(const LAS u32x2*)(Vt + (16 * dt + fr) * 200 + 32 * k6 + 16 + 4 * fq);
                    vf.u = (u32x4){lo.x, lo.y, hi.x, hi.y};
                    o[dt] = mfma16(vf.b, pf.b, o[dt]);
                }
            }
        }
#pragma unroll
        for (int dt = 0; dt < 4; ++dt) {
            u32x2 w; w.x = cvt_pk_bf16(o[dt][0] * rl, o[dt][1] * rl); w.y = cvt_pk_bf16(o[dt][2] * rl, o[dt][3] * rl);
            *(u32x2*)(ymix + (row0 + t) * DM + 512 + hh * 64 + 16 * dt + 4 * fq) = w;
        }
    }
}

__device__ __forceinline__ void mixer_phase_a(const Params& p, LAS unsigned char* lds) {
    for (int u = blockIdx.x; u < 256; u += gridDim.x) {
        const int bh = u >> 2, seg = u & 3, b = bh >> 2, h = bh & 3;
        hgrn_unit(p, b * 4096 + seg * 1024, 16, h, (const float*)(p.ws + W_ZERO), (float*)(p.ws + W_SSEG) + (size_t)u * 16384, seg ? 1 : 0,
                  (float*)(p.ws + W_DSEG) + (size_t)u * 128, lds);
    }
}
__device__ __forceinline__ void mixer_phase_b(const Params& p, LAS unsigned char* lds) {
    for (int it = blockIdx.x; it < 192 + 2112 + 128; it += gridDim.x) {
        if (it < 192) hgrn_fix_unit(p, it / 3, 1 + it % 3, lds);
        else if (it < 192 + 2112) attn_unit(p, it - 192, lds);
        else { const int su = it - 192 - 2112, sb = su >> 2, h = su & 3; hgrn_unit(p, TP + sb * 64, 1, h, p.state + (size_t)su * 16384, p.out + O_STS + (size_t)su * 16384, 0, nullptr, lds); }
    }
}

__global__ void __launch_bounds__(512, 2) mk_fwd(Params p) {
    extern __shared__ __attribute__((aligned(16))) unsigned char lds_raw[];
    LAS unsigned char* lds = (LAS unsigned char*)lds_raw;
    cg::grid_group grid = cg::this_grid();
    float* mod = (float*)(p.ws + W_MOD);
    bf16_t* hbuf = (bf16_t*)(p.ws + W_H);
    bf16_t* hidden = (bf16_t*)(p.ws + W_BIG);
    float* xres = p.out + O_Y;
    pg8::StaticOrder so;
#ifndef PH_MASK
#define PH_MASK 0x7FF
#endif
#define PHASE_BEGIN(i) if (((PH_MASK >> (i)) & 1) && p.ph_lo <= (i) && (i) < p.ph_hi) { if ((i) > p.ph_lo) grid.sync();
#define PHASE_END }
    bf16_t* hb2 = (bf16_t*)(p.ws + W_HB2);
    float* ssq2 = (float*)(p.ws + W_SSQ); float* ssq3 = ssq2 + T;
    float* shwi = (float*)(p.ws + W_SHWI); float* shwu = (float*)(p.ws + W_SHWU);
    bf16_t* ash = (bf16_t*)(p.ws + W_ASH);
    PHASE_BEGIN(0) phase0(p, lds); PHASE_END
    PHASE_BEGIN(1) {
        norm_mod_phase(p.x_p, p.x_s, p.g_ffn1, mod, 0, 1, hbuf);
        for (int i = blockIdx.x * 512 + threadIdx.x; i < 2 * 256 * DM; i += gridDim.x * 512) {
            const int w = i / (256 * DM), r = (i / DM) & 255, k = i & (DM - 1);
            ash[i] = r < NB ? (bf16_t)(cvt_pk_bf16(mod[(size_t)r * NMOD + (w ? 6 : 3) * DM + k], 0.f) & 0xffffu) : (bf16_t)0;
        }
    } PHASE_END
    PHASE_BEGIN(2) {
        { so.init(T, 2 * DFF, gridDim.x, blockIdx.x); pg8::Gemm g{hbuf, (const bf16_t*)(p.ws + W_UP1), T, 2 * DFF, DM}; EpiSwiglu e{hidden, nullptr, nullptr}; pg8::gemm_phase(lds, g, so, e); }
        { so.init(256, DIN, gridDim.x, (blockIdx.x + 80) & 255); pg8::Gemm g{ash, (const bf16_t*)(p.ws + W_IN), 256, DIN, DM}; EpiPlainF32 e{shwi, DIN}; pg8::gemm_phase(lds, g, so, e); }
        { so.init(256, 2 * DFF, gridDim.x, (blockIdx.x + 69) & 255); pg8::Gemm g{ash + 256 * DM, (const bf16_t*)(p.ws + W_UP2), 256, 2 * DFF, DM}; EpiPlainF32 e{shwu, 2 * DFF}; pg8::gemm_phase(lds, g, so, e); }
    } PHASE_END
    PHASE_BEGIN(3) { so.init(T, DM, gridDim.x, blockIdx.x); pg8::Gemm g{hidden, (const bf16_t*)(p.ws + W_DN1), T, DM, DFF}; EpiResid e{p.x_p, p.x_s, xres, mod + 2 * DM, hbuf, p.g_mix, mod + 4 * DM, ssq2, 0.5f, 0}; pg8::gemm_phase(lds, g, so, e); } PHASE_END
    PHASE_BEGIN(4) { so.init(T, DIN, gridDim.x, blockIdx.x); pg8::Gemm g{hbuf, (const bf16_t*)(p.ws + W_IN), T, DIN, DM}; EpiInproj e{p.ws + W_BIG, p.lb_logits, p.out, ssq2, shwi}; pg8::gemm_phase(lds, g, so, e); } PHASE_END
    PHASE_BEGIN(5) mixer_phase_a(p, lds); PHASE_END
    PHASE_BEGIN(6) mixer_phase_b(p, lds); PHASE_END
    PHASE_BEGIN(7) { so.init(T, DM, gridDim.x, blockIdx.x); pg8::Gemm g{hbuf, (const bf16_t*)(p.ws + W_OUT), T, DM, DM}; EpiResid e{xres, xres + (size_t)TP * DM, xres, mod + 5 * DM, hb2, p.g_ffn2, mod + 7 * DM, ssq3, 1.0f, 0}; pg8::gemm_phase(lds, g, so, e); } PHASE_END
    PHASE_BEGIN(8) { so.init(T, 2 * DFF, gridDim.x, blockIdx.x); pg8::Gemm g{hb2, (const bf16_t*)(p.ws + W_UP2), T, 2 * DFF, DM}; EpiSwiglu e{hidden, ssq3, shwu}; pg8::gemm_phase(lds, g, so, e); } PHASE_END
    PHASE_BEGIN(9) { so.init(T, DM, gridDim.x, blockIdx.x); pg8::Gemm g{hidden, (const bf16_t*)(p.ws + W_DN2), T, DM, DFF}; EpiResid e{xres, xres + (size_t)TP * DM, xres, mod + 8 * DM, nullptr, nullptr, nullptr, nullptr, 0.5f, 0}; pg8::gemm_phase(lds, g, so, e); } PHASE_END
    PHASE_BEGIN(10) final_norm_phase(xres, p.g_final); PHASE_END
}

extern "C" void kernel_launch(void* const* d_in, const int* in_sizes, int n_in, void* d_out, int out_size, void* d_ws, size_t ws_size, hipStream_t stream) {
    static int grid_blocks = 0;
    if (!grid_blocks) {
        int dev = 0, cus = 0, per_cu = 0;
        hipGetDevice(&dev);
        hipDeviceGetAttribute(&cus, hipDeviceAttributeMultiprocessorCount, dev);
        hipFuncSetAttribute((const void*)mk_fwd, hipFuncAttributeMaxDynamicSharedMemorySize, LDS_BYTES);
        hipOccupancyMaxActiveBlocksPerMultiprocessor(&per_cu, (const void*)mk_fwd, 512, LDS_BYTES);
        if (per_cu < 1) per_cu = 1;
        grid_blocks = cus * per_cu;
        if (grid_blocks > 256) grid_blocks = 256;
        if (ws_size < WS_NEED) fprintf(stderr, "kernel_launch: workspace too small: %zu < %zu\n", ws_size, (size_t)WS_NEED);
    }
    Params p{};
    const float** pp = (const float**)&p;
    for (int i = 0; i < 22; ++i) pp[i] = (const float*)d_in[i];
    p.out = (float*)d_out; p.ws = (unsigned char*)d_ws;
#if MK_LAUNCHES == 1
    p.ph_lo = 0; p.ph_hi = NPHASE;
    void* args[] = {&p};
    hipError_t e = hipLaunchCooperativeKernel((const void*)mk_fwd, dim3(grid_blocks), dim3(512), args, LDS_BYTES, stream);
    if (e != hipSuccess) fprintf(stderr, "cooperative launch failed: %s (grid %d)\n", hipGetErrorString(e), grid_blocks);
#else
    for (int i = 0; i < NPHASE; ++i) { p.ph_lo = i; p.ph_hi = i + 1; hipLaunchKernelGGL(mk_fwd, dim3(grid_blocks), dim3(512), LDS_BYTES, stream, p); }
#endif
}
```

Baseline: 3.940 ms.

## Split phases for prompt/sample overlap, bf16 residual stream, XCD-local grid barrier

Replaces cooperative grid.sync with a custom hierarchical per-XCD atomic barrier and re-partitions the persistent kernel into more phases. The small sample-row GEMMs now overlap the head of the next prompt GEMM, and the final RMSNorm's sum-of-squares is fused into the last down-projection epilogue. The residual stream is kept in bf16 inside the output buffer instead of fp32, and the HGRN gate gets a separate buffer. Other changes: register-prefetched residual rows in the epilogues, a rewritten weight-conversion tile without LDS, and a vectorized adaLN strip. Together these aim to cut barrier cost and tail idle time, at the cost of bf16 rounding of the residual and a more fragile hand-written barrier.

```diff
diff --git a/kernel.hip b/kernel.hip
--- a/kernel.hip
+++ b/kernel.hip
@@ -16,7 +16,7 @@
 
 constexpr int TP = 65536, TS = 2048, T = TP + TS, DM = 1024, DFF = 2816, DIN = 2816, NB = 48, NMOD = 9216;
 constexpr int LDS_BYTES = 131072 + 8192;
-constexpr int NPHASE = 11;
+constexpr int NPHASE = 14;
 
 constexpr size_t O_Y = 0, O_STP = (size_t)T * DM, O_CKP = O_STP + 16 * 4 * 16384, O_CVP = O_CKP + 16 * 16384, O_STS = O_CVP + 16 * 16384,
                  O_CKS = O_STS + 32 * 4 * 16384, O_CVS = O_CKS + 32 * 16384;
@@ -25,8 +25,10 @@
                  W_ZERO = W_MOD + (size_t)NB * NMOD * 4, W_H = W_ZERO + 65536, W_BIG = W_H + (size_t)T * DM * 2;
 constexpr size_t Z_Q = 0, Z_K = Z_Q + (size_t)T * 512 * 2, Z_V = Z_K + (size_t)T * 512 * 2, Z_OG = Z_V + (size_t)T * 512 * 2, Z_SQ = Z_OG + (size_t)T * 512 * 2,
                  Z_G = Z_SQ + (size_t)T * 512 * 2, Z_SK = Z_G + (size_t)T * 512 * 4, Z_SV = Z_SK + (size_t)T * 128 * 2, Z_END = Z_SV + (size_t)T * 128 * 2;
-constexpr size_t W_SSEG = W_BIG + Z_END, W_DSEG = W_SSEG + (size_t)64 * 4 * 16384 * 4, W_HB2 = W_DSEG + (size_t)64 * 4 * 128 * 4, W_SSQ = W_HB2 + (size_t)T * DM * 2  , W_SHWI = W_SSQ + (size_t)2 * T * 4  ,
-                 W_SHWU = W_SHWI + (size_t)256 * DIN * 4  , W_ASH = W_SHWU + (size_t)256 * 2 * DFF * 4  , WS_NEED = W_ASH + (size_t)2 * 256 * DM * 2;
+constexpr size_t W_SSEG = W_BIG + Z_END, W_DSEG = W_SSEG + (size_t)64 * 4 * 16384 * 4, W_HB2 = W_DSEG + (size_t)64 * 4 * 128 * 4, W_SSQ = W_HB2 + (size_t)T * DM * 2  , W_SHWI = W_SSQ + (size_t)3 * T * 4  ,
+                 W_SHWU = W_SHWI + (size_t)256 * DIN * 4  , W_ASH = W_SHWU + (size_t)256 * 2 * DFF * 4  , W_BAR = W_ASH + (size_t)2 * 256 * DM * 2  , W_ZG = W_BAR + 16384  ,
+                 WS_NEED = W_ZG + (size_t)T * 512 * 4;
+constexpr size_t Z_G2 = W_ZG - W_BIG;
 
 struct Params {
     const float *x_p, *x_s, *state, *cache_k, *cache_v, *c_p, *c_s, *w_ada, *b_ada, *g_ffn1, *w_up1, *w_down1, *g_mix, *w_in, *lb_logits, *g_hgrn, *sinks, *w_out,
@@ -53,13 +55,14 @@
 struct Unit { int pm, pn; };
 struct Gemm { const bf16_t* A; const bf16_t* Bt; int M, N, K; };
 struct StaticOrder {
-    int nM, nN, nwg, G, c;
-    __device__ void init(int M, int N, int G_, int c_) { nM = M / BM; nN = N / BM; nwg = nM * nN; G = G_; c = c_; }
+    int nM, nN, nwg, G, c, pm0, L0, L1;
+    __device__ void init(int M, int N, int G_, int c_, int pm0_ = 0) { nM = M / BM; nN = N / BM; nwg = nM * nN; G = G_; c = c_; pm0 = pm0_; L0 = 0; L1 = nwg; }
+    __device__ void range(int a, int b) { L0 = a; L1 = b; }
     __device__ bool next(int i, Unit& u) const {
-        const long L = (long)i * G + c; if (L >= nwg) return false;
+        const long L = (long)L0 + (long)i * G + c; if (L >= L1) return false;
         int wgid = (int)L; { const int q = nwg / NXCD, r = nwg % NXCD, xcd = wgid % NXCD, off = wgid / NXCD; wgid = (xcd < r ? xcd * (q + 1) : r * (q + 1) + (xcd - r) * q) + off; }
         const int nig = WGM * nN, gid = wgid / nig, fm = gid * WGM, gsz = (nM - fm) < WGM ? (nM - fm) : WGM;
-        u.pm = fm + ((wgid % nig) % gsz); u.pn = (wgid % nig) / gsz; return true;
+        u.pm = pm0 + fm + ((wgid % nig) % gsz); u.pn = (wgid % nig) / gsz; return true;
     }
 };
 
@@ -165,26 +168,32 @@
     bf16_t* H; const float* ssq; const float* shw;
     __device__ __forceinline__ void operator()(const f32x4 (&acc)[2][2][4][2], const Unit& u, int wr, int wc, int fr, int fq) const {
         const int row0 = u.pm * 256 + wr * 64 + fr, col0 = u.pn * 128 + wc * 32 + 8 * fq;
-#pragma unroll
-        for (int ai = 0; ai < 2; ++ai) {
-            f32x4 sg[2], su[2];
-            if (ssq) {
+        const bool fused = ssq != nullptr;
+        float rq[2][4]; f32x4 sg[2][2], su[2][2];
+        if (fused) {
+#pragma unroll
+            for (int ai = 0; ai < 2; ++ai) {
                 const int b = u.pm < 256 ? (u.pm >> 4) : 16 + (u.pm - 256) * 4 + ai * 2 + wr;
                 const float* sp = shw + (size_t)b * (2 * DFF) + u.pn * 256 + wc * 32 + 8 * fq;
-                sg[0] = *(const f32x4*)sp; sg[1] = *(const f32x4*)(sp + 4); su[0] = *(const f32x4*)(sp + 128); su[1] = *(const f32x4*)(sp + 132);
-            }
+                sg[ai][0] = *(const f32x4*)sp; sg[ai][1] = *(const f32x4*)(sp + 4); su[ai][0] = *(const f32x4*)(sp + 128); su[ai][1] = *(const f32x4*)(sp + 132);
+#pragma unroll
+                for (int m = 0; m < 4; ++m) rq[ai][m] = ssq[row0 + ai * 128 + m * 16];
+            }
+        }
+#pragma unroll
+        for (int ai = 0; ai < 2; ++ai) {
 #pragma unroll
             for (int m = 0; m < 4; ++m) {
                 const int row = row0 + ai * 128 + m * 16;
                 bf16_t* rowp = H + (size_t)row * DFF + col0;
-                const float r = ssq ? rsqrtf(ssq[row] * (1.0f / DM) + 1e-6f) : 1.0f;
+                const float r = fused ? rsqrtf(rq[ai][m] * (1.0f / DM) + 1e-6f) : 1.0f;
                 float v[8];
 #pragma unroll
                 for (int n = 0; n < 2; ++n)
 #pragma unroll
                     for (int j = 0; j < 4; ++j) {
                         float g = acc[ai][0][m][n][j], uu = acc[ai][1][m][n][j];
-                        if (ssq) { g = g * r + sg[n][j]; uu = uu * r + su[n][j]; }
+                        if (fused) { g = g * r + sg[ai][n][j]; uu = uu * r + su[ai][n][j]; }
                         v[n * 4 + j] = fsilu(g) * uu;
                     }
                 u32x4 w; w.x = cvt_pk_bf16(v[0], v[1]); w.y = cvt_pk_bf16(v[2], v[3]); w.z = cvt_pk_bf16(v[4], v[5]); w.w = cvt_pk_bf16(v[6], v[7]);
@@ -210,60 +219,69 @@
             }
     }
 };
-struct EpiResid {
-    static constexpr bool PERM = false;
-    const float* xa; const float* xb; float* out; const float* gate;
+template <int MODE, bool BASE16> struct EpiResid {
+    static constexpr bool PERM = true;
+    const float* xa; const float* xb; const bf16_t* xr; bf16_t* xo; const float* gate;
     bf16_t* an; const float* gn; const float* scn; float* ssq;
     float coef; int pad_;
+    struct Row { f32x4 f[2][2]; u32x4 h[2]; };
+    __device__ __forceinline__ void loadrow(Row& r, const Unit& u, int ai, int m, int wr, int fr, int col0) const {
+        const int row = u.pm * 256 + ai * 128 + wr * 64 + m * 16 + fr;
+        if (BASE16) {
+#pragma unroll
+            for (int bj = 0; bj < 2; ++bj) r.h[bj] = *(const u32x4*)(xr + (size_t)row * DM + col0 + bj * 128);
+        } else {
+            const float* bp = (row < TP ? xa + (size_t)row * DM : xb + (size_t)(row - TP) * DM) + col0;
+#pragma unroll
+            for (int bj = 0; bj < 2; ++bj)
+#pragma unroll
+                for (int n = 0; n < 2; ++n) r.f[bj][n] = *(const f32x4*)(bp + bj * 128 + n * 4);
+        }
+    }
     __device__ __forceinline__ void operator()(const f32x4 (&acc)[2][2][4][2], const Unit& u, int wr, int wc, int fr, int fq) const {
-        const int col0 = u.pn * 256 + wc * 32 + 4 * fq;
-        const float* const xa = this->xa; const float* const xb = this->xb; float* const out = this->out; const float* const gate = this->gate; const float coef = this->coef;
-        bf16_t* const an = this->an; const float* const gn = this->gn; const float* const scn = this->scn; float* const ssq = this->ssq;
+        const int col0 = u.pn * 256 + wc * 32 + 8 * fq;
+        Row xbuf[2];
+        loadrow(xbuf[0], u, 0, 0, wr, fr, col0);
+        f32x4 gv[2][2], gs[2][2];
 #pragma unroll
         for (int ai = 0; ai < 2; ++ai) {
-            const int b = u.pm < 256 ? (u.pm >> 4) : 16 + (u.pm - 256) * 4 + ai * 2 + wr;
-            const float* gp = gate + (size_t)b * NMOD + col0;
-            f32x4 gv[2][2], gs[2][2];
-#pragma unroll
-            for (int bj = 0; bj < 2; ++bj)
-#pragma unroll
-                for (int n = 0; n < 2; ++n) {
-                    gv[bj][n] = *(const f32x4*)(gp + bj * 128 + n * 16) * coef;
-                    if (an) gs[bj][n] = *(const f32x4*)(gn + col0 + bj * 128 + n * 16) * (*(const f32x4*)(scn + (size_t)b * NMOD + col0 + bj * 128 + n * 16) + 1.0f);
+            if (ai == 0 || u.pm >= 256) {
+                const int b = u.pm < 256 ? (u.pm >> 4) : 16 + (u.pm - 256) * 4 + ai * 2 + wr;
+                const float* gp = gate + (size_t)b * NMOD + col0;
+#pragma unroll
+                for (int bj = 0; bj < 2; ++bj)
+#pragma unroll
+                    for (int n = 0; n < 2; ++n) {
+                        gv[bj][n] = *(const f32x4*)(gp + bj * 128 + n * 4) * coef;
+                        if (MODE == 1) gs[bj][n] = *(const f32x4*)(gn + col0 + bj * 128 + n * 4) * (*(const f32x4*)(scn + (size_t)b * NMOD + col0 + bj * 128 + n * 4) + 1.0f);
+                        if (MODE == 2) gs[bj][n] = *(const f32x4*)(gn + col0 + bj * 128 + n * 4);
+                    }
+            }
+#pragma unroll
+            for (int m = 0; m < 4; ++m) {
+                const int cur = (ai * 4 + m) & 1;
+                if (ai * 4 + m + 1 < 8) loadrow(xbuf[cur ^ 1], u, (ai * 4 + m + 1) >> 2, (ai * 4 + m + 1) & 3, wr, fr, col0);
+                const int row = u.pm * 256 + ai * 128 + wr * 64 + m * 16 + fr;
+                float sq = 0.f;
+#pragma unroll
+                for (int bj = 0; bj < 2; ++bj) {
+                    u32x4 w, wx;
+#pragma unroll
+                    for (int n = 0; n < 2; ++n) {
+                        f32x4 base;
+                        if (BASE16) { const unsigned lo = n ? xbuf[cur].h[bj].z : xbuf[cur].h[bj].x, hi = n ? xbuf[cur].h[bj].w : xbuf[cur].h[bj].y; base = (f32x4){bf_lo(lo), bf_hi(lo), bf_lo(hi), bf_hi(hi)}; }
+                        else base = xbuf[cur].f[bj][n];
+                        const f32x4 x = base + gv[bj][n] * acc[ai][bj][m][n];
+                        sq += x[0] * x[0] + x[1] * x[1] + x[2] * x[2] + x[3] * x[3];
+                        const f32x4 y = x * gs[bj][n];
+                        if (n == 0) { w.x = cvt_pk_bf16(y[0], y[1]); w.y = cvt_pk_bf16(y[2], y[3]); wx.x = cvt_pk_bf16(x[0], x[1]); wx.y = cvt_pk_bf16(x[2], x[3]); }
+                        else { w.z = cvt_pk_bf16(y[0], y[1]); w.w = cvt_pk_bf16(y[2], y[3]); wx.z = cvt_pk_bf16(x[0], x[1]); wx.w = cvt_pk_bf16(x[2], x[3]); }
+                    }
+                    if (MODE == 1) *(u32x4*)(xo + (size_t)row * DM + col0 + bj * 128) = wx;
+                    *(u32x4*)(an + (size_t)row * DM + col0 + bj * 128) = w;
                 }
-#pragma unroll
-            for (int mh = 0; mh < 2; ++mh) {
-                f32x4 xv[2][2][2];
-#pragma unroll
-                for (int mi = 0; mi < 2; ++mi) {
-                    const int row = u.pm * 256 + ai * 128 + wr * 64 + (2 * mh + mi) * 16 + fr;
-                    const float* bp = (row < TP ? xa + (size_t)row * DM : xb + (size_t)(row - TP) * DM) + col0;
-#pragma unroll
-                    for (int bj = 0; bj < 2; ++bj)
-#pragma unroll
-                        for (int n = 0; n < 2; ++n) xv[mi][bj][n] = *(const f32x4*)(bp + bj * 128 + n * 16);
-                }
-#pragma unroll
-                for (int mi = 0; mi < 2; ++mi) {
-                    const int m = 2 * mh + mi;
-                    const int row = u.pm * 256 + ai * 128 + wr * 64 + m * 16 + fr;
-                    float* op = out + (size_t)row * DM + col0;
-                    float sq = 0.f;
-#pragma unroll
-                    for (int bj = 0; bj < 2; ++bj)
-#pragma unroll
-                        for (int n = 0; n < 2; ++n) {
-                            const f32x4 x = xv[mi][bj][n] + gv[bj][n] * acc[ai][bj][m][n];
-                            *(f32x4*)(op + bj * 128 + n * 16) = x;
-                            if (an) {
-                                sq += x[0] * x[0] + x[1] * x[1] + x[2] * x[2] + x[3] * x[3];
-                                const f32x4 y = x * gs[bj][n];
-                                u32x2 w; w.x = cvt_pk_bf16(y[0], y[1]); w.y = cvt_pk_bf16(y[2], y[3]);
-                                *(u32x2*)(an + (size_t)row * DM + col0 + bj * 128 + n * 16) = w;
-                            }
-                        }
-                    if (an) { sq += __shfl_xor(sq, 16); sq += __shfl_xor(sq, 32); if (fq == 0) __hip_atomic_fetch_add(ssq + row, sq, __ATOMIC_RELAXED, __HIP_MEMORY_SCOPE_AGENT); }
-                }
+                sq += __shfl_xor(sq, 16); sq += __shfl_xor(sq, 32);
+                if (fq == 0) __hip_atomic_fetch_add(ssq + row, sq, __ATOMIC_RELAXED, __HIP_MEMORY_SCOPE_AGENT);
             }
         }
     }
@@ -278,6 +296,11 @@
         const int row0 = u.pm * 256 + wr * 64 + fr, cw = wc * 32 + 8 * fq;
         const int pn = u.pn;
         f32x4 acc[2][2][4][2];
+        float rq[2][4];
+#pragma unroll
+        for (int ai = 0; ai < 2; ++ai)
+#pragma unroll
+            for (int m = 0; m < 4; ++m) rq[ai][m] = ssq[row0 + ai * 128 + m * 16];
 #pragma unroll
         for (int ai = 0; ai < 2; ++ai) {
             const int b = u.pm < 256 ? (u.pm >> 4) : 16 + (u.pm - 256) * 4 + ai * 2 + wr;
@@ -287,7 +310,7 @@
             for (int bj = 0; bj < 2; ++bj) { sh[bj][0] = *(const f32x4*)(sp + bj * 128); sh[bj][1] = *(const f32x4*)(sp + bj * 128 + 4); }
 #pragma unroll
             for (int m = 0; m < 4; ++m) {
-                const float r = rsqrtf(ssq[row0 + ai * 128 + m * 16] * (1.0f / DM) + 1e-6f);
+                const float r = rsqrtf(rq[ai][m] * (1.0f / DM) + 1e-6f);
 #pragma unroll
                 for (int bj = 0; bj < 2; ++bj)
 #pragma unroll
@@ -295,7 +318,7 @@
             }
         }
         if (pn == 2 || pn == 3) {
-            bf16_t* zk = (bf16_t*)(big + Z_K); float* zg = (float*)(big + Z_G);
+            bf16_t* zk = (bf16_t*)(big + Z_K); float* zg = (float*)(big + Z_G2);
 #pragma unroll
             for (int bj = 0; bj < 2; ++bj) {
                 const int cc = (pn - 2) * 256 + bj * 128 + cw;
@@ -362,33 +385,31 @@
     }
 };
 
-__device__ __forceinline__ void cvt_tile(const float* src, bf16_t* dst, int K, int N, int mode, int tile, LAS float* tl) {
-    const int tid = threadIdx.x;
-    const int ntn = N >> 6, tk = tile / ntn, tn = tile - tk * ntn, k0 = tk * 64, n0 = tn * 64;
-#pragma unroll
-    for (int i = 0; i < 2; ++i) {
-        const int r = (tid >> 4) + 32 * i, c4 = (tid & 15) * 4;
-        const f32x4 v = *(const f32x4*)(src + (size_t)(k0 + r) * N + n0 + c4);
-        tl[r * 65 + c4 + 0] = v[0]; tl[r * 65 + c4 + 1] = v[1]; tl[r * 65 + c4 + 2] = v[2]; tl[r * 65 + c4 + 3] = v[3];
-    }
-    __syncthreads();
-    const int n = tid >> 3, kq = tid & 7;
-    float v[8];
-#pragma unroll
-    for (int j = 0; j < 8; ++j) v[j] = tl[(kq * 8 + j) * 65 + n];
-    int nd = n0 + n;
+__device__ __forceinline__ void cvt_tile(const float* src, bf16_t* dst, int K, int N, int mode, int tile, int lane) {
+    const int ntn = N >> 6, tk = tile / ntn, tn = tile - tk * ntn, k0 = tk * 64, n = tn * 64 + lane;
+    int nd = n;
     if (mode == 1) { if (nd < DFF) nd = 256 * (nd >> 7) + (nd & 127); else { const int uu = nd - DFF; nd = 256 * (uu >> 7) + 128 + (uu & 127); } }
-    u32x4 w; w.x = cvt_pk_bf16(v[0], v[1]); w.y = cvt_pk_bf16(v[2], v[3]); w.z = cvt_pk_bf16(v[4], v[5]); w.w = cvt_pk_bf16(v[6], v[7]);
-    *(u32x4*)(dst + (size_t)nd * K + k0 + kq * 8) = w;
-    __syncthreads();
+    const float* sp = src + (size_t)k0 * N + n;
+    bf16_t* dp = dst + (size_t)nd * K + k0;
+#pragma unroll
+    for (int h = 0; h < 2; ++h) {
+        float v[32];
+#pragma unroll
+        for (int j = 0; j < 32; ++j) v[j] = sp[(size_t)(h * 32 + j) * N];
+#pragma unroll
+        for (int q = 0; q < 4; ++q) {
+            u32x4 w; w.x = cvt_pk_bf16(v[8 * q], v[8 * q + 1]); w.y = cvt_pk_bf16(v[8 * q + 2], v[8 * q + 3]); w.z = cvt_pk_bf16(v[8 * q + 4], v[8 * q + 5]); w.w = cvt_pk_bf16(v[8 * q + 6], v[8 * q + 7]);
+            *(u32x4*)(dp + h * 32 + q * 8) = w;
+        }
+    }
 }
 
 __device__ __forceinline__ void adaln_strip(const Params& p, int strip, LAS unsigned char* lds) {
     LAS float* sc = (LAS float*)lds;
-    const int tid = threadIdx.x, col = tid & 63, kg = tid >> 6;
-    float acc[NB];
-#pragma unroll
-    for (int b = 0; b < NB; ++b) acc[b] = 0.f;
+    const int tid = threadIdx.x, lane = tid & 63, c2 = (lane & 31) * 2, kg = (tid >> 6) * 2 + (lane >> 5);
+    float acc0[NB], acc1[NB];
+#pragma unroll
+    for (int b = 0; b < NB; ++b) { acc0[b] = 0.f; acc1[b] = 0.f; }
     for (int ch = 0; ch < 4; ++ch) {
         __syncthreads();
         for (int e = tid; e < NB * 256; e += 512) {
@@ -397,18 +418,27 @@
             sc[kk * NB + b] = c / (1.0f + expf(-c));
         }
         __syncthreads();
-        for (int kk = 0; kk < 32; ++kk) {
-            const int kl = kg * 32 + kk, k = ch * 256 + kl;
-            const float w = p.w_ada[(size_t)k * NMOD + strip * 64 + col];
-            const LAS f32x4* s4 = (const LAS f32x4*)(sc + kl * NB);
-#pragma unroll
-            for (int b4 = 0; b4 < NB / 4; ++b4) { const f32x4 s = s4[b4]; acc[4 * b4] += s[0] * w; acc[4 * b4 + 1] += s[1] * w; acc[4 * b4 + 2] += s[2] * w; acc[4 * b4 + 3] += s[3] * w; }
+        f32x2 wv[16];
+#pragma unroll
+        for (int kk = 0; kk < 16; ++kk) wv[kk] = *(const f32x2*)(p.w_ada + (size_t)(ch * 256 + kg * 16 + kk) * NMOD + strip * 64 + c2);
+#pragma unroll
+        for (int kk = 0; kk < 16; ++kk) {
+            const LAS f32x4* s4 = (const LAS f32x4*)(sc + (kg * 16 + kk) * NB);
+#pragma unroll
+            for (int b4 = 0; b4 < NB / 4; ++b4) {
+                const f32x4 s = s4[b4];
+#pragma unroll
+                for (int j = 0; j < 4; ++j) { acc0[4 * b4 + j] += s[j] * wv[kk].x; acc1[4 * b4 + j] += s[j] * wv[kk].y; }
+            }
         }
     }
     __syncthreads();
     LAS float* red = (LAS float*)lds;
 #pragma unroll
-    for (int b = 0; b < NB; ++b) red[(kg * NB + b) * 64 + col] = acc[b];
+    for (int b = 0; b < NB; ++b) {
+        const float a0 = acc0[b] + __shfl_xor(acc0[b], 32), a1 = acc1[b] + __shfl_xor(acc1[b], 32);
+        if (lane < 32) { red[((tid >> 6) * NB + b) * 64 + c2] = a0; red[((tid >> 6) * NB + b) * 64 + c2 + 1] = a1; }
+    }
     __syncthreads();
     float* mod = (float*)(p.ws + W_MOD);
     for (int e = tid; e < NB * 64; e += 512) {
@@ -433,15 +463,17 @@
         }
     }
     for (int i = blockIdx.x * 512 + threadIdx.x; i < 16384; i += gridDim.x * 512) ((float*)(p.ws + W_ZERO))[i] = 0.f;
-    for (int i = blockIdx.x * 512 + threadIdx.x; i < 2 * T; i += gridDim.x * 512) ((float*)(p.ws + W_SSQ))[i] = 0.f;
-    LAS float* tl = (LAS float*)lds;
-    for (int t = blockIdx.x; t < 5184; t += gridDim.x) {
-        if (t < 1408) cvt_tile(p.w_up1, (bf16_t*)(p.ws + W_UP1), DM, 2 * DFF, 1, t, tl);
-        else if (t < 2112) cvt_tile(p.w_down1, (bf16_t*)(p.ws + W_DN1), DFF, DM, 0, t - 1408, tl);
-        else if (t < 2816) cvt_tile(p.w_in, (bf16_t*)(p.ws + W_IN), DM, DIN, 0, t - 2112, tl);
-        else if (t < 3072) cvt_tile(p.w_out, (bf16_t*)(p.ws + W_OUT), DM, DM, 0, t - 2816, tl);
-        else if (t < 4480) cvt_tile(p.w_up2, (bf16_t*)(p.ws + W_UP2), DM, 2 * DFF, 1, t - 3072, tl);
-        else cvt_tile(p.w_down2, (bf16_t*)(p.ws + W_DN2), DFF, DM, 0, t - 4480, tl);
+    for (int i = blockIdx.x * 512 + threadIdx.x; i < 3 * T; i += gridDim.x * 512) ((float*)(p.ws + W_SSQ))[i] = 0.f;
+    if (blockIdx.x < 144 && gridDim.x > 160) return;
+    const int wid = threadIdx.x >> 6, lane = threadIdx.x & 63;
+    const int cb = gridDim.x > 160 ? (int)blockIdx.x - 144 : (int)blockIdx.x, ncb = gridDim.x > 160 ? (int)gridDim.x - 144 : (int)gridDim.x;
+    for (int t = cb * 8 + wid; t < 5184; t += ncb * 8) {
+        if (t < 1408) cvt_tile(p.w_up1, (bf16_t*)(p.ws + W_UP1), DM, 2 * DFF, 1, t, lane);
+        else if (t < 2112) cvt_tile(p.w_down1, (bf16_t*)(p.ws + W_DN1), DFF, DM, 0, t - 1408, lane);
+        else if (t < 2816) cvt_tile(p.w_in, (bf16_t*)(p.ws + W_IN), DM, DIN, 0, t - 2112, lane);
+        else if (t < 3072) cvt_tile(p.w_out, (bf16_t*)(p.ws + W_OUT), DM, DM, 0, t - 2816, lane);
+        else if (t < 4480) cvt_tile(p.w_up2, (bf16_t*)(p.ws + W_UP2), DM, 2 * DFF, 1, t - 3072, lane);
+        else cvt_tile(p.w_down2, (bf16_t*)(p.ws + W_DN2), DFF, DM, 0, t - 4480, lane);
     }
 }
 
@@ -472,55 +504,65 @@
 }
 __device__ __forceinline__ void norm_mod_phase(const float* xa, const float* xb, const float* gvec, const float* mod, int shift_idx, int scale_idx, bf16_t* h) {
     const int wid = threadIdx.x >> 6, lane = threadIdx.x & 63, stride = gridDim.x * 8;
-    for (int row = blockIdx.x * 8 + wid; row < T; row += 2 * stride) {
-        const int row2 = row + stride; const bool has2 = row2 < T; const int r2 = has2 ? row2 : row;
-        const float* s1 = row < TP ? xa + (size_t)row * DM : xb + (size_t)(row - TP) * DM;
-        const float* s2 = r2 < TP ? xa + (size_t)r2 * DM : xb + (size_t)(r2 - TP) * DM;
-        f32x4 v1[4], v2[4];
-#pragma unroll
-        for (int i = 0; i < 2; ++i) { v1[2 * i] = *(const f32x4*)(s1 + i * 512 + lane * 8); v1[2 * i + 1] = *(const f32x4*)(s1 + i * 512 + lane * 8 + 4); }
-#pragma unroll
-        for (int i = 0; i < 2; ++i) { v2[2 * i] = *(const f32x4*)(s2 + i * 512 + lane * 8); v2[2 * i + 1] = *(const f32x4*)(s2 + i * 512 + lane * 8 + 4); }
-        norm_mod_row(v1, gvec, mod + (size_t)batch_of_row(row) * NMOD, shift_idx, scale_idx, h + (size_t)row * DM, lane);
-        if (has2) norm_mod_row(v2, gvec, mod + (size_t)batch_of_row(r2) * NMOD, shift_idx, scale_idx, h + (size_t)r2 * DM, lane);
-    }
-}
-__device__ __forceinline__ void final_norm_phase(float* x, const float* gvec) {
-    const int wid = threadIdx.x >> 6, lane = threadIdx.x & 63, stride = gridDim.x * 8;
-    for (int row = blockIdx.x * 8 + wid; row < T; row += 2 * stride) {
-        const int row2 = row + stride; const bool has2 = row2 < T; const int r2 = has2 ? row2 : row;
-        float* s1 = x + (size_t)row * DM; float* s2 = x + (size_t)r2 * DM;
-        f32x4 v1[4], v2[4];
-#pragma unroll
-        for (int i = 0; i < 4; ++i) v1[i] = *(const f32x4*)(s1 + i * 256 + lane * 4);
-#pragma unroll
-        for (int i = 0; i < 4; ++i) v2[i] = *(const f32x4*)(s2 + i * 256 + lane * 4);
-        float ss1 = 0.f, ss2 = 0.f;
-#pragma unroll
-        for (int i = 0; i < 4; ++i) { ss1 += v1[i][0] * v1[i][0] + v1[i][1] * v1[i][1] + v1[i][2] * v1[i][2] + v1[i][3] * v1[i][3]; ss2 += v2[i][0] * v2[i][0] + v2[i][1] * v2[i][1] + v2[i][2] * v2[i][2] + v2[i][3] * v2[i][3]; }
-        ss1 = wave_sum(ss1); ss2 = wave_sum(ss2);
-        const float r1 = rsqrtf(ss1 * (1.0f / DM) + 1e-6f), r2s = rsqrtf(ss2 * (1.0f / DM) + 1e-6f);
-#pragma unroll
-        for (int i = 0; i < 4; ++i) { const f32x4 g = *(const f32x4*)(gvec + i * 256 + lane * 4); *(f32x4*)(s1 + i * 256 + lane * 4) = v1[i] * r1 * g; if (has2) *(f32x4*)(s2 + i * 256 + lane * 4) = v2[i] * r2s * g; }
-    }
-}
-
-constexpr int HG_QS = 0, HG_KS = 17408, HG_KT = 34816, HG_VT = 53248, HG_AS = 71680, HG_ST = 80896, HG_DEC = 115712, HG_TOT = 116224, HG_SSQ = 118272;
+    for (int row = blockIdx.x * 8 + wid; row < T; row += 4 * stride) {
+        int rr[4]; bool ok[4]; f32x4 v[4][4];
+#pragma unroll
+        for (int q = 0; q < 4; ++q) {
+            ok[q] = row + q * stride < T; rr[q] = ok[q] ? row + q * stride : row;
+            const float* sp = rr[q] < TP ? xa + (size_t)rr[q] * DM : xb + (size_t)(rr[q] - TP) * DM;
+#pragma unroll
+            for (int i = 0; i < 2; ++i) { v[q][2 * i] = *(const f32x4*)(sp + i * 512 + lane * 8); v[q][2 * i + 1] = *(const f32x4*)(sp + i * 512 + lane * 8 + 4); }
+        }
+#pragma unroll
+        for (int q = 0; q < 4; ++q)
+            if (ok[q]) norm_mod_row(v[q], gvec, mod + (size_t)batch_of_row(rr[q]) * NMOD, shift_idx, scale_idx, h + (size_t)rr[q] * DM, lane);
+    }
+}
+template <int PART> __device__ __forceinline__ void final_norm_phase(float* y, const bf16_t* a, const float* ssq, int blk, int nblk) {
+    const int wid = threadIdx.x >> 6, lane = threadIdx.x & 63, stride = nblk * 8;
+    constexpr int R = PART == 0 ? TP - 1024 : 1024 + TS;
+    for (int idx = blk * 8 + wid; idx < R; idx += 4 * stride) {
+        int rr[4]; bool ok[4]; u32x4 v[4][2]; float sq[4];
+#pragma unroll
+        for (int q = 0; q < 4; ++q) {
+            ok[q] = idx + q * stride < R; const int ix = ok[q] ? idx + q * stride : idx;
+            rr[q] = PART == 0 ? (ix < 32768 ? ix : ix + 1024) : (ix < 1024 ? 32768 + ix : TP + ix - 1024);
+            const bf16_t* sp = a + (size_t)rr[q] * DM;
+            v[q][0] = *(const u32x4*)(sp + lane * 8); v[q][1] = *(const u32x4*)(sp + 512 + lane * 8);
+            sq[q] = ssq[rr[q]];
+        }
+#pragma unroll
+        for (int q = 0; q < 4; ++q) {
+            const float r = rsqrtf(sq[q] * (1.0f / DM) + 1e-6f);
+            if (ok[q]) {
+                float* dp = y + (size_t)rr[q] * DM;
+#pragma unroll
+                for (int i = 0; i < 2; ++i) {
+                    const u32x4 w = v[q][i];
+                    *(f32x4*)(dp + i * 512 + lane * 8) = (f32x4){bf_lo(w.x) * r, bf_hi(w.x) * r, bf_lo(w.y) * r, bf_hi(w.y) * r};
+                    *(f32x4*)(dp + i * 512 + lane * 8 + 4) = (f32x4){bf_lo(w.z) * r, bf_hi(w.z) * r, bf_lo(w.w) * r, bf_hi(w.w) * r};
+                }
+            }
+        }
+    }
+}
+
+constexpr int HG_QS = 0, HG_KS = 17408, HG_KT = 34816, HG_VT = 53248, HG_AS = 71680, HG_ST = 80896, HG_DEC = 115712, HG_TOT = 116224  , HG_SSQ = 120320;
 __device__ __forceinline__ f32x4 mfma16(bf16x8 a, bf16x8 b, f32x4 c) { return __builtin_amdgcn_mfma_f32_16x16x32_bf16(a, b, c, 0, 0, 0); }
 
 __device__ __forceinline__ void hgrn_unit(const Params& p, int row0, int nc, int h, const float* S0, float* Sout, int mode, float* Dout, LAS unsigned char* lds) {
     unsigned char* big = p.ws + W_BIG;
     bf16_t* zq = (bf16_t*)(big + Z_Q); const bf16_t* zk = (const bf16_t*)(big + Z_K); const bf16_t* zv = (const bf16_t*)(big + Z_V);
-    const bf16_t* zog = (const bf16_t*)(big + Z_OG); float* zg = (float*)(big + Z_G);
+    const bf16_t* zog = (const bf16_t*)(big + Z_OG); float* zg = (float*)(big + Z_G2);
     bf16_t* ymix = (bf16_t*)(p.ws + W_H);
     LAS bf16_t* Qs = (LAS bf16_t*)(lds + HG_QS); LAS bf16_t* Ks = (LAS bf16_t*)(lds + HG_KS); LAS bf16_t* Kt = (LAS bf16_t*)(lds + HG_KT);
     LAS bf16_t* Vt = (LAS bf16_t*)(lds + HG_VT); LAS bf16_t* As = (LAS bf16_t*)(lds + HG_AS); LAS bf16_t* St = (LAS bf16_t*)(lds + HG_ST);
     LAS float* dec = (LAS float*)(lds + HG_DEC); LAS float* tot = (LAS float*)(lds + HG_TOT); LAS float* ssq = (LAS float*)(lds + HG_SSQ);
     const int tid = threadIdx.x, wid = __builtin_amdgcn_readfirstlane(tid >> 6), lane = tid & 63, fr = lane & 15, fq = lane >> 4;
-    const int sg = wid >> 1, kc0 = (wid & 1) << 6, kcol = kc0 + lane;
+    const int tg = wid, c2 = 2 * lane;
     const int ttile = wid & 3, half = wid >> 2;
     const int vs = lane, v8 = wid;
-    const unsigned lo_e = (unsigned)lane, lo_v = (unsigned)lane * 512u;
+    const unsigned lo_e = (unsigned)lane * 2u, lo_v = (unsigned)lane * 512u;
 
     __syncthreads();
     f32x4 Sacc[8];
@@ -534,49 +576,49 @@
         u32x2 w; w.x = cvt_pk_bf16(Sacc[vt][0], Sacc[vt][1]); w.y = cvt_pk_bf16(Sacc[vt][2], Sacc[vt][3]);
         *(LAS u32x2*)(St + (16 * vt + fr) * 136 + 16 * wid + 4 * fq) = w;
     }
-    float gg[16]; bf16_t qq[16], kk[16]; u32x4 vv[2];
+    f32x2 gg[8]; unsigned qq[8], kk[8]; u32x4 vv[2];
     {
-        const size_t ub = ((size_t)row0 + 16 * sg) * 512 + h * 128 + kc0;
+        const size_t ub = ((size_t)row0 + 8 * tg) * 512 + h * 128;
         const float* gp = zg + ub; const bf16_t* qp = zq + ub; const bf16_t* kp = zk + ub;
 #pragma unroll
-        for (int i = 0; i < 16; ++i) { gg[i] = gp[i * 512 + lo_e]; qq[i] = qp[i * 512 + lo_e]; kk[i] = kp[i * 512 + lo_e]; }
+        for (int i = 0; i < 8; ++i) { gg[i] = *(const f32x2*)(gp + i * 512 + lo_e); qq[i] = *(const unsigned*)(qp + i * 512 + lo_e); kk[i] = *(const unsigned*)(kp + i * 512 + lo_e); }
         const bf16_t* vp = zv + (size_t)row0 * 512 + h * 128 + v8 * 8;
 #pragma unroll
         for (int i = 0; i < 2; ++i) vv[i] = *(const u32x4*)(vp + i * 64 + lo_v);
     }
-    float ecum = 1.0f;
+    f32x2 ecum = {1.0f, 1.0f};
     for (int c = 0; c < nc; ++c) {
         const size_t rowc = (size_t)row0 + (size_t)c * 64;
 #pragma unroll
-        for (int i = 1; i < 16; ++i) gg[i] += gg[i - 1];
-        tot[sg * 128 + kcol] = gg[15];
+        for (int i = 1; i < 8; ++i) gg[i] += gg[i - 1];
+        *(LAS f32x2*)(tot + tg * 128 + c2) = gg[7];
         __syncthreads();
         {
-            const float t0 = tot[kcol], t1 = tot[128 + kcol], t2 = tot[256 + kcol], t3 = tot[384 + kcol];
-            const float off = (sg > 0 ? t0 : 0.f) + (sg > 1 ? t1 : 0.f) + (sg > 2 ? t2 : 0.f);
-            const float blast = (t0 + t1) + (t2 + t3);
-            const float edec = __expf(blast);
-            if (sg == 0) dec[kcol] = edec;
-            unsigned kt[8];
-#pragma unroll
-            for (int i = 0; i < 16; i += 2) {
-                float kt2[2];
+            f32x2 off = {0.f, 0.f}, blast = {0.f, 0.f};
+#pragma unroll
+            for (int j = 0; j < 8; ++j) { const f32x2 t = *(const LAS f32x2*)(tot + j * 128 + c2); blast += t; if (j < tg) off += t; }
+            const f32x2 edec = {__expf(blast.x), __expf(blast.y)};
+            if (tg == 0) *(LAS f32x2*)(dec + c2) = edec;
+            unsigned kt0[4], kt1[4];
+#pragma unroll
+            for (int i = 0; i < 8; i += 2) {
+                float ka[2], kb[2];
 #pragma unroll
                 for (int j = 0; j < 2; ++j) {
-                    const float bb = off + gg[i + j];
-                    const float eb = __expf(bb), einv = __expf(-bb);
-                    const float qf = bf2f(qq[i + j]) * eb, kh = bf2f(kk[i + j]) * einv;
-                    kt2[j] = kh * edec;
-                    const int s = 16 * sg + i + j;
-                    Qs[s * 136 + kcol] = (bf16_t)(cvt_pk_bf16(qf, 0.f) & 0xffffu);
-                    Ks[s * 136 + kcol] = (bf16_t)(cvt_pk_bf16(kh, 0.f) & 0xffffu);
-                    if (mode) (zq + (rowc + 16 * sg) * 512 + h * 128 + kc0)[(i + j) * 512 + lo_e] = (bf16_t)(cvt_pk_bf16(qf * ecum, 0.f) & 0xffffu);
+                    const f32x2 bb = off + gg[i + j];
+                    const float eb0 = __expf(bb.x), ei0 = __expf(-bb.x), eb1 = __expf(bb.y), ei1 = __expf(-bb.y);
+                    const float q0 = bf_lo(qq[i + j]) * eb0, q1 = bf_hi(qq[i + j]) * eb1, k0 = bf_lo(kk[i + j]) * ei0, k1 = bf_hi(kk[i + j]) * ei1;
+                    ka[j] = k0 * edec.x; kb[j] = k1 * edec.y;
+                    const int s = 8 * tg + i + j;
+                    *(LAS unsigned*)(Qs + s * 136 + c2) = cvt_pk_bf16(q0, q1);
+                    *(LAS unsigned*)(Ks + s * 136 + c2) = cvt_pk_bf16(k0, k1);
+                    if (mode) *(unsigned*)((zq + (rowc + 8 * tg) * 512 + h * 128) + (i + j) * 512 + lo_e) = cvt_pk_bf16(q0 * ecum.x, q1 * ecum.y);
                 }
-                kt[i >> 1] = cvt_pk_bf16(kt2[0], kt2[1]);
+                kt0[i >> 1] = cvt_pk_bf16(ka[0], ka[1]); kt1[i >> 1] = cvt_pk_bf16(kb[0], kb[1]);
             }
             ecum *= edec;
-            *(LAS u32x4*)(Kt + kcol * 72 + 16 * sg) = (u32x4){kt[0], kt[1], kt[2], kt[3]};
-            *(LAS u32x4*)(Kt + kcol * 72 + 16 * sg + 8) = (u32x4){kt[4], kt[5], kt[6], kt[7]};
+            *(LAS u32x4*)(Kt + c2 * 72 + 8 * tg) = (u32x4){kt0[0], kt0[1], kt0[2], kt0[3]};
+            *(LAS u32x4*)(Kt + (c2 + 1) * 72 + 8 * tg) = (u32x4){kt1[0], kt1[1], kt1[2], kt1[3]};
 #pragma unroll
             for (int i = 0; i < 2; ++i) {
                 const int vb = (v8 + 8 * i) * 8;
@@ -586,10 +628,10 @@
         }
         {
             const size_t rown = (size_t)row0 + (size_t)(c + 1 < nc ? c + 1 : c) * 64;
-            const size_t ub = (rown + 16 * sg) * 512 + h * 128 + kc0;
+            const size_t ub = (rown + 8 * tg) * 512 + h * 128;
             const float* gp = zg + ub; const bf16_t* qp = zq + ub; const bf16_t* kp = zk + ub;
 #pragma unroll
-            for (int i = 0; i < 16; ++i) { gg[i] = gp[i * 512 + lo_e]; qq[i] = qp[i * 512 + lo_e]; kk[i] = kp[i * 512 + lo_e]; }
+            for (int i = 0; i < 8; ++i) { gg[i] = *(const f32x2*)(gp + i * 512 + lo_e); qq[i] = *(const unsigned*)(qp + i * 512 + lo_e); kk[i] = *(const unsigned*)(kp + i * 512 + lo_e); }
             const bf16_t* vp = zv + rown * 512 + h * 128 + v8 * 8;
 #pragma unroll
             for (int i = 0; i < 2; ++i) vv[i] = *(const u32x4*)(vp + i * 64 + lo_v);
@@ -600,7 +642,7 @@
             const bf16_t* ogp = zog + (rowc + 16 * ttile) * 512 + h * 128 + 64 * half;
             const unsigned lo_o = (unsigned)fr * 512u + 4u * fq;
 #pragma unroll
-            for (int i = 0; i < 4; ++i) og[i] = *(const u32x2*)(ogp + 16 * i + lo_o);
+            for (int i = 0; i < 4; ++i) og[i] = mode ? (u32x2){0u, 0u} : *(const u32x2*)(ogp + 16 * i + lo_o);
         }
         __syncthreads();
         bf16x8 Qf[4];
@@ -677,13 +719,13 @@
     for (int vt = 0; vt < 8; ++vt)
 #pragma unroll
         for (int r = 0; r < 4; ++r) Sout[(size_t)(16 * wid + 4 * fq + r) * 128 + 16 * vt + fr] = Sacc[vt][r];
-    if (Dout && sg == 0) Dout[kcol] = ecum;
+    if (Dout && tg == 0) *(f32x2*)(Dout + c2) = ecum;
     __syncthreads();
 }
 
 __device__ __forceinline__ void hgrn_fix_unit(const Params& p, int bh, int seg, LAS unsigned char* lds) {
     const unsigned char* big = p.ws + W_BIG;
-    const bf16_t* zq = (const bf16_t*)(big + Z_Q); const bf16_t* zog = (const bf16_t*)(big + Z_OG); const float* zg = (const float*)(big + Z_G);
+    const bf16_t* zq = (const bf16_t*)(big + Z_Q); const bf16_t* zog = (const bf16_t*)(big + Z_OG); const float* zg = (const float*)(big + Z_G2);
     const float* sseg = (const float*)(p.ws + W_SSEG) + (size_t)bh * 4 * 16384; const float* dseg = (const float*)(p.ws + W_DSEG) + (size_t)bh * 4 * 128;
     bf16_t* ymix = (bf16_t*)(p.ws + W_H);
     LAS bf16_t* St = (LAS bf16_t*)(lds + HG_ST); LAS float* ssq = (LAS float*)(lds + HG_SSQ);
@@ -701,9 +743,12 @@
             const f32x4 d = *(const f32x4*)(dseg + j * 128 + 16 * wid + 4 * fq);
             if (j == seg) {
                 float* so_ = p.out + O_STP + (size_t)bh * 16384;
-#pragma unroll
-                for (int vt = 0; vt < 8; ++vt) { const float* sp = sseg + (size_t)j * 16384 + (size_t)(16 * wid) * 128 + 16 * vt; float* op = so_ + (size_t)(16 * wid) * 128 + 16 * vt;
-                    op[so] = d[0] * S[vt][0] + sp[so]; op[so + 128] = d[1] * S[vt][1] + sp[so + 128]; op[so + 256] = d[2] * S[vt][2] + sp[so + 256]; op[so + 384] = d[3] * S[vt][3] + sp[so + 384]; }
+                f32x4 fin[8];
+#pragma unroll
+                for (int vt = 0; vt < 8; ++vt) { const float* sp = sseg + (size_t)j * 16384 + (size_t)(16 * wid) * 128 + 16 * vt; fin[vt] = (f32x4){sp[so], sp[so + 128], sp[so + 256], sp[so + 384]}; }
+#pragma unroll
+                for (int vt = 0; vt < 8; ++vt) { float* op = so_ + (size_t)(16 * wid) * 128 + 16 * vt;
+                    op[so] = d[0] * S[vt][0] + fin[vt][0]; op[so + 128] = d[1] * S[vt][1] + fin[vt][1]; op[so + 256] = d[2] * S[vt][2] + fin[vt][2]; op[so + 384] = d[3] * S[vt][3] + fin[vt][3]; }
             } else {
 #pragma unroll
                 for (int vt = 0; vt < 8; ++vt) { const float* sp = sseg + (size_t)j * 16384 + (size_t)(16 * wid) * 128 + 16 * vt;
@@ -723,13 +768,24 @@
 #pragma unroll
     for (int i = 0; i < 4; ++i) gn[i] = *(const f32x4*)(p.g_hgrn + 16 * (4 * half + i) + 4 * fq);
     const unsigned lo_q = (unsigned)fr * 512u + 8u * fq, lo_o = (unsigned)fr * 512u + 4u * fq;
+    bf16x8 Qf[4]; f32x4 acc[4]; u32x2 og[4];
+    {
+        const size_t rowt = row0 + 16 * ttile;
+#pragma unroll
+        for (int k4 = 0; k4 < 4; ++k4) Qf[k4] = *(const bf16x8*)(zq + rowt * 512 + h * 128 + 32 * k4 + lo_q);
+#pragma unroll
+        for (int i = 0; i < 4; ++i) { acc[i] = *(const f32x4*)(zg + rowt * 512 + h * 128 + 64 * half + 16 * i + lo_o); og[i] = *(const u32x2*)(zog + rowt * 512 + h * 128 + 64 * half + 16 * i + lo_o); }
+    }
     for (int c = 0; c < 16; ++c) {
         const size_t rowt = row0 + (size_t)c * 64 + 16 * ttile;
-        bf16x8 Qf[4]; f32x4 acc[4]; u32x2 og[4];
-#pragma unroll
-        for (int k4 = 0; k4 < 4; ++k4) Qf[k4] = *(const bf16x8*)(zq + rowt * 512 + h * 128 + 32 * k4 + lo_q);
-#pragma unroll
-        for (int i = 0; i < 4; ++i) { acc[i] = *(const f32x4*)(zg + rowt * 512 + h * 128 + 64 * half + 16 * i + lo_o); og[i] = *(const u32x2*)(zog + rowt * 512 + h * 128 + 64 * half + 16 * i + lo_o); }
+        bf16x8 Qn[4]; f32x4 an[4]; u32x2 ogn[4];
+        {
+            const size_t rown = row0 + (size_t)(c < 15 ? c + 1 : c) * 64 + 16 * ttile;
+#pragma unroll
+            for (int k4 = 0; k4 < 4; ++k4) Qn[k4] = *(const bf16x8*)(zq + rown * 512 + h * 128 + 32 * k4 + lo_q);
+#pragma unroll
+            for (int i = 0; i < 4; ++i) { an[i] = *(const f32x4*)(zg + rown * 512 + h * 128 + 64 * half + 16 * i + lo_o); ogn[i] = *(const u32x2*)(zog + rown * 512 + h * 128 + 64 * half + 16 * i + lo_o); }
+        }
         float sq = 0.f;
 #pragma unroll
         for (int i = 0; i < 4; ++i) {
@@ -749,6 +805,8 @@
             u32x2 w; w.x = cvt_pk_bf16(o0, o1); w.y = cvt_pk_bf16(o2, o3);
             *(u32x2*)(ymix + rowt * DM + h * 128 + 64 * half + 16 * i + ((unsigned)fr * 1024u + 4u * fq)) = w;
         }
+#pragma unroll
+        for (int i = 0; i < 4; ++i) { Qf[i] = Qn[i]; acc[i] = an[i]; og[i] = ogn[i]; }
     }
     __syncthreads();
 }
@@ -763,35 +821,59 @@
     int kvh, jb0; size_t row0; bool sample; int sb = 0, bb = 0, cc = 0;
     if (a < 2048) { bb = a >> 7; cc = (a >> 1) & 63; kvh = a & 1; row0 = (size_t)bb * 4096 + (size_t)cc * 64; jb0 = cc >= 2 ? 0 : 2 - cc; sample = false; }
     else { const int s2 = a - 2048; sb = s2 >> 1; kvh = s2 & 1; row0 = (size_t)TP + (size_t)sb * 64; jb0 = 0; sample = true; }
-    __syncthreads();
-    for (int jb = jb0; jb < 3; ++jb) {
-        const int ks = tid >> 3, kd8 = tid & 7;
-        const int vsx = tid & 63, vd8 = tid >> 6;
-        u32x4 kw, vw;
-        if (sample && jb < 2) {
-            const float* kp = p.cache_k + ((size_t)(sb * 128 + jb * 64 + ks) * 2 + kvh) * 64 + kd8 * 8;
-            const float* vp = p.cache_v + ((size_t)(sb * 128 + jb * 64 + vsx) * 2 + kvh) * 64 + vd8 * 8;
-            const f32x4 k0 = *(const f32x4*)kp, k1 = *(const f32x4*)(kp + 4), v0 = *(const f32x4*)vp, v1 = *(const f32x4*)(vp + 4);
-            kw = (u32x4){cvt_pk_bf16(k0[0], k0[1]), cvt_pk_bf16(k0[2], k0[3]), cvt_pk_bf16(k1[0], k1[1]), cvt_pk_bf16(k1[2], k1[3])};
-            vw = (u32x4){cvt_pk_bf16(v0[0], v0[1]), cvt_pk_bf16(v0[2], v0[3]), cvt_pk_bf16(v1[0], v1[1]), cvt_pk_bf16(v1[2], v1[3])};
-        } else {
-            const size_t kr = sample ? row0 : row0 - 128 + (size_t)jb * 64;
-            kw = *(const u32x4*)(zsk + (kr + ks) * 128 + kvh * 64 + kd8 * 8);
-            vw = *(const u32x4*)(zsv + (kr + vsx) * 128 + kvh * 64 + vd8 * 8);
-        }
-        *(LAS u32x4*)(Ks + (jb * 64 + ks) * 72 + kd8 * 8) = kw;
-#pragma unroll
-        for (int j = 0; j < 4; ++j) { const unsigned w = vw[j]; Vt[(vd8 * 8 + 2 * j) * 200 + jb * 64 + vsx] = (bf16_t)(w & 0xffffu); Vt[(vd8 * 8 + 2 * j + 1) * 200 + jb * 64 + vsx] = (bf16_t)(w >> 16); }
-    }
-    __syncthreads();
+    const int ks = tid >> 3, kd8 = tid & 7;
+    const int vsx = tid & 63, vd8 = tid >> 6;
+    u32x4 kw[3], vw[3];
+#pragma unroll
+    for (int jb = 0; jb < 3; ++jb) {
+        const size_t kr = (!sample && jb >= jb0) ? row0 - 128 + (size_t)jb * 64 : row0;
+        kw[jb] = *(const u32x4*)(zsk + (kr + ks) * 128 + kvh * 64 + kd8 * 8);
+        vw[jb] = *(const u32x4*)(zsv + (kr + vsx) * 128 + kvh * 64 + vd8 * 8);
+    }
+    const bf16_t* qbase = zsq + (row0 + 16 * (wid & 3) + fr) * 512 + (kvh * 4 + (wid >> 2)) * 64 + 8 * fq;
+    bf16x8 Qf[2];
+#pragma unroll
+    for (int kd = 0; kd < 2; ++kd) Qf[kd] = *(const bf16x8*)(qbase + 32 * kd);
+    __syncthreads();
+    if (!sample) {
+#pragma unroll
+        for (int jb = 0; jb < 3; ++jb) {
+            if (jb >= jb0) {
+                *(LAS u32x4*)(Ks + (jb * 64 + ks) * 72 + kd8 * 8) = kw[jb];
+#pragma unroll
+                for (int j = 0; j < 4; ++j) { const unsigned w = vw[jb][j]; Vt[(vd8 * 8 + 2 * j) * 200 + jb * 64 + vsx] = (bf16_t)(w & 0xffffu); Vt[(vd8 * 8 + 2 * j + 1) * 200 + jb * 64 + vsx] = (bf16_t)(w >> 16); }
+            }
+        }
+    } else {
 #pragma unroll 1
-    for (int task = wid; task < 16; task += 8) {
+        for (int jb = 0; jb < 3; ++jb) {
+            u32x4 kq, vq;
+            if (jb < 2) {
+                const float* kp = p.cache_k + ((size_t)(sb * 128 + jb * 64 + ks) * 2 + kvh) * 64 + kd8 * 8;
+                const float* vp = p.cache_v + ((size_t)(sb * 128 + jb * 64 + vsx) * 2 + kvh) * 64 + vd8 * 8;
+                const f32x4 k0 = *(const f32x4*)kp, k1 = *(const f32x4*)(kp + 4), v0 = *(const f32x4*)vp, v1 = *(const f32x4*)(vp + 4);
+                kq = (u32x4){cvt_pk_bf16(k0[0], k0[1]), cvt_pk_bf16(k0[2], k0[3]), cvt_pk_bf16(k1[0], k1[1]), cvt_pk_bf16(k1[2], k1[3])};
+                vq = (u32x4){cvt_pk_bf16(v0[0], v0[1]), cvt_pk_bf16(v0[2], v0[3]), cvt_pk_bf16(v1[0], v1[1]), cvt_pk_bf16(v1[2], v1[3])};
+            } else {
+                kq = *(const u32x4*)(zsk + (row0 + ks) * 128 + kvh * 64 + kd8 * 8);
+                vq = *(const u32x4*)(zsv + (row0 + vsx) * 128 + kvh * 64 + vd8 * 8);
+            }
+            *(LAS u32x4*)(Ks + (jb * 64 + ks) * 72 + kd8 * 8) = kq;
+#pragma unroll
+            for (int j = 0; j < 4; ++j) { const unsigned w = vq[j]; Vt[(vd8 * 8 + 2 * j) * 200 + jb * 64 + vsx] = (bf16_t)(w & 0xffffu); Vt[(vd8 * 8 + 2 * j + 1) * 200 + jb * 64 + vsx] = (bf16_t)(w >> 16); }
+        }
+    }
+    __syncthreads();
+#pragma unroll 1
+    for (int ti = 0; ti < 2; ++ti) {
+        const int task = wid + 8 * ti;
         const int gi = task >> 2, tt = task & 3, hh = kvh * 4 + gi;
         const int t = 16 * tt + fr;
         const float slope = exp2f(-(float)(hh + 1)), sink = p.sinks[hh];
-        bf16x8 Qf[2];
-#pragma unroll
-        for (int kd = 0; kd < 2; ++kd) Qf[kd] = *(const bf16x8*)(zsq + (row0 + t) * 512 + hh * 64 + 32 * kd + 8 * fq);
+        int tq = t + 128; asm volatile("" : "+v"(tq));
+        bf16x8 Qn[2];
+#pragma unroll
+        for (int kd = 0; kd < 2; ++kd) Qn[kd] = *(const bf16x8*)(qbase + 128 + 32 * kd);
         f32x4 sc[12];
         float mx = sink;
 #pragma unroll
@@ -803,7 +885,7 @@
 #pragma unroll
                 for (int r = 0; r < 4; ++r) {
                     const int s = 16 * tile + 4 * fq + r;
-                    const float d = fabsf((float)(t + 128 - s));
+                    const float d = fabsf((float)(tq - s));
                     acc[r] = acc[r] * 0.125f - slope * d;
                     mx = fmaxf(mx, acc[r]);
                 }
@@ -841,6 +923,7 @@
             u32x2 w; w.x = cvt_pk_bf16(o[dt][0] * rl, o[dt][1] * rl); w.y = cvt_pk_bf16(o[dt][2] * rl, o[dt][3] * rl);
             *(u32x2*)(ymix + (row0 + t) * DM + 512 + hh * 64 + 16 * dt + 4 * fq) = w;
         }
+        Qf[0] = Qn[0]; Qf[1] = Qn[1];
     }
 }
 
@@ -851,32 +934,117 @@
                   (float*)(p.ws + W_DSEG) + (size_t)u * 128, lds);
     }
 }
+__device__ __forceinline__ void mixer_small_item(const Params& p, int it, LAS unsigned char* lds) {
+    if (it < 2112) attn_unit(p, it, lds);
+    else { const int su = it - 2112, sb = su >> 2, h = su & 3; hgrn_unit(p, TP + sb * 64, 1, h, p.state + (size_t)su * 16384, p.out + O_STS + (size_t)su * 16384, 0, nullptr, lds); }
+}
 __device__ __forceinline__ void mixer_phase_b(const Params& p, LAS unsigned char* lds) {
-    for (int it = blockIdx.x; it < 192 + 2112 + 128; it += gridDim.x) {
-        if (it < 192) hgrn_fix_unit(p, it / 3, 1 + it % 3, lds);
-        else if (it < 192 + 2112) attn_unit(p, it - 192, lds);
-        else { const int su = it - 192 - 2112, sb = su >> 2, h = su & 3; hgrn_unit(p, TP + sb * 64, 1, h, p.state + (size_t)su * 16384, p.out + O_STS + (size_t)su * 16384, 0, nullptr, lds); }
-    }
-}
+    if (gridDim.x == 256) {
+        const int b = blockIdx.x;
+        if (b < 192) hgrn_fix_unit(p, b / 3, 1 + b % 3, lds);
+        const int i0 = b < 64 ? 8 * b : (b < 192 ? 512 + 7 * (b - 64) : 1408 + 13 * (b - 192)), n = b < 64 ? 8 : (b < 192 ? 7 : 13);
+        for (int i = 0; i < n; ++i) mixer_small_item(p, i0 + i, lds);
+    } else {
+        for (int it = blockIdx.x; it < 192 + 2240; it += gridDim.x) {
+            if (it < 192) hgrn_fix_unit(p, it / 3, 1 + it % 3, lds);
+            else mixer_small_item(p, it - 192, lds);
+        }
+    }
+}
+
+#define XB_TMO      128
+#define XB_XCNT(j)  (256  + 64 * (j))
+#define XB_XSUB(j)  (1280 + 64 * (j))
+#define XB_XGEN(j)  (2304 + 64 * (j))
+#define XB_TOP      3328
+#define XB_TOPGEN   3392
+#define XCD_BAR_WORDS 3456
+#define XB_SPIN_CAP (1u << 18)
+
+__device__ __forceinline__ unsigned xb_ld(unsigned* p)              { return __hip_atomic_load(p, __ATOMIC_RELAXED, __HIP_MEMORY_SCOPE_AGENT); }
+__device__ __forceinline__ unsigned xb_add(unsigned* p, unsigned v) { return __hip_atomic_fetch_add(p, v, __ATOMIC_RELAXED, __HIP_MEMORY_SCOPE_AGENT); }
+__device__ __forceinline__ unsigned xb_xcc_id() { return (unsigned)__builtin_amdgcn_s_getreg((3 << 11) | 20) & 0xFu; }
+#define XB_SPIN(cond, bar) do { unsigned _sp = 0; while (cond) { __builtin_amdgcn_s_sleep(1); \
+    if ((++_sp & 255u) == 0u) { if (xb_ld(&(bar)[XB_TMO])) break; if (_sp > XB_SPIN_CAP) { atomicAdd(&(bar)[XB_TMO], 1u); break; } } } } while (0)
+
+struct XcdBarrier {
+    unsigned* bar; unsigned x;
+    volatile LAS unsigned* st;
+};
+
+__device__ __forceinline__ XcdBarrier xcd_barrier_post(unsigned* bar, volatile LAS unsigned* st) {
+    XcdBarrier b; b.bar = bar; b.x = xb_xcc_id(); b.st = st;
+    if (threadIdx.x == 0) (void)xb_add(&bar[XB_XCNT(b.x)], 1u);
+    return b;
+}
+__device__ __forceinline__ void xcd_barrier_complete(unsigned* bar, unsigned x, unsigned& nloc, unsigned& nx) {
+    const unsigned G = gridDim.x * gridDim.y * gridDim.z;
+    unsigned sum, cnt, mine, sp = 0u;
+    for (;;) {
+        sum = 0u; cnt = 0u; mine = 0u;
+#pragma unroll
+        for (unsigned j = 0; j < 16; ++j) { const unsigned c = xb_ld(&bar[XB_XCNT(j)]); sum += c; cnt += (c > 0u) ? 1u : 0u; mine = (j == x) ? c : mine; }
+        if (sum == G) break;
+        __builtin_amdgcn_s_sleep(1);
+        if ((++sp & 255u) == 0u) { if (xb_ld(&bar[XB_TMO])) break; if (sp > XB_SPIN_CAP) { atomicAdd(&bar[XB_TMO], 1u); break; } }
+    }
+    nloc = mine > 0u ? mine : 1u; nx = cnt > 0u ? cnt : 1u;
+}
+
+__device__ __forceinline__ void xcd_barrier(const XcdBarrier& b) {
+    asm volatile("s_waitcnt vmcnt(0)" ::: "memory");
+    __syncthreads();
+    if (threadIdx.x == 0) {
+        unsigned* bar = b.bar;
+        __builtin_amdgcn_s_waitcnt(0);
+        unsigned nloc = b.st[0], nx = b.st[1];
+        if (nloc == 0u) { xcd_barrier_complete(bar, b.x, nloc, nx); b.st[0] = nloc; b.st[1] = nx; }
+        const unsigned old = xb_add(&bar[XB_XSUB(b.x)], 1u);
+        const unsigned gen = old / nloc;
+        if (old + 1u == (gen + 1u) * nloc) {
+            __builtin_amdgcn_fence(__ATOMIC_RELEASE, "agent");
+            asm volatile("s_waitcnt vmcnt(0)" ::: "memory");
+            const unsigned og = xb_add(&bar[XB_TOP], 1u);
+            const unsigned tg = og / nx;
+            if (og + 1u == (tg + 1u) * nx) xb_add(&bar[XB_TOPGEN], 1u);
+            else XB_SPIN(xb_ld(&bar[XB_TOPGEN]) == tg, bar);
+            __builtin_amdgcn_fence(__ATOMIC_ACQUIRE, "agent");
+            xb_add(&bar[XB_XGEN(b.x)], 1u);
+            asm volatile("s_waitcnt vmcnt(0)" ::: "memory");
+        } else {
+            XB_SPIN(xb_ld(&bar[XB_XGEN(b.x)]) == gen, bar);
+            __builtin_amdgcn_fence(__ATOMIC_ACQUIRE, "agent");
+            asm volatile("s_waitcnt vmcnt(0)" ::: "memory");
+        }
+    }
+    __syncthreads();
+}
+
 
 __global__ void __launch_bounds__(512, 2) mk_fwd(Params p) {
     extern __shared__ __attribute__((aligned(16))) unsigned char lds_raw[];
     LAS unsigned char* lds = (LAS unsigned char*)lds_raw;
     cg::grid_group grid = cg::this_grid();
+    volatile LAS unsigned* xst = (volatile LAS unsigned*)(lds + 131072 + 256);
+    if (threadIdx.x == 0) { xst[0] = 0u; xst[1] = 0u; }
+    __syncthreads();
+    const XcdBarrier xb = xcd_barrier_post((unsigned*)(p.ws + W_BAR), xst);
     float* mod = (float*)(p.ws + W_MOD);
     bf16_t* hbuf = (bf16_t*)(p.ws + W_H);
     bf16_t* hidden = (bf16_t*)(p.ws + W_BIG);
     float* xres = p.out + O_Y;
+    bf16_t* xr = (bf16_t*)(p.out + O_Y);
     pg8::StaticOrder so;
 #ifndef PH_MASK
-#define PH_MASK 0x7FF
+#define PH_MASK 0x3FFF
 #endif
-#define PHASE_BEGIN(i) if (((PH_MASK >> (i)) & 1) && p.ph_lo <= (i) && (i) < p.ph_hi) { if ((i) > p.ph_lo) grid.sync();
+#define PHASE_BEGIN(i) if (((PH_MASK >> (i)) & 1) && p.ph_lo <= (i) && (i) < p.ph_hi) { if ((i) > p.ph_lo) xcd_barrier(xb);
 #define PHASE_END }
     bf16_t* hb2 = (bf16_t*)(p.ws + W_HB2);
     float* ssq2 = (float*)(p.ws + W_SSQ); float* ssq3 = ssq2 + T;
     float* shwi = (float*)(p.ws + W_SHWI); float* shwu = (float*)(p.ws + W_SHWU);
     bf16_t* ash = (bf16_t*)(p.ws + W_ASH);
+    if (p.ph_hi > NPHASE) grid.sync();
     PHASE_BEGIN(0) phase0(p, lds); PHASE_END
     PHASE_BEGIN(1) {
         norm_mod_phase(p.x_p, p.x_s, p.g_ffn1, mod, 0, 1, hbuf);
@@ -890,14 +1058,35 @@
         { so.init(256, DIN, gridDim.x, (blockIdx.x + 80) & 255); pg8::Gemm g{ash, (const bf16_t*)(p.ws + W_IN), 256, DIN, DM}; EpiPlainF32 e{shwi, DIN}; pg8::gemm_phase(lds, g, so, e); }
         { so.init(256, 2 * DFF, gridDim.x, (blockIdx.x + 69) & 255); pg8::Gemm g{ash + 256 * DM, (const bf16_t*)(p.ws + W_UP2), 256, 2 * DFF, DM}; EpiPlainF32 e{shwu, 2 * DFF}; pg8::gemm_phase(lds, g, so, e); }
     } PHASE_END
-    PHASE_BEGIN(3) { so.init(T, DM, gridDim.x, blockIdx.x); pg8::Gemm g{hidden, (const bf16_t*)(p.ws + W_DN1), T, DM, DFF}; EpiResid e{p.x_p, p.x_s, xres, mod + 2 * DM, hbuf, p.g_mix, mod + 4 * DM, ssq2, 0.5f, 0}; pg8::gemm_phase(lds, g, so, e); } PHASE_END
-    PHASE_BEGIN(4) { so.init(T, DIN, gridDim.x, blockIdx.x); pg8::Gemm g{hbuf, (const bf16_t*)(p.ws + W_IN), T, DIN, DM}; EpiInproj e{p.ws + W_BIG, p.lb_logits, p.out, ssq2, shwi}; pg8::gemm_phase(lds, g, so, e); } PHASE_END
-    PHASE_BEGIN(5) mixer_phase_a(p, lds); PHASE_END
-    PHASE_BEGIN(6) mixer_phase_b(p, lds); PHASE_END
-    PHASE_BEGIN(7) { so.init(T, DM, gridDim.x, blockIdx.x); pg8::Gemm g{hbuf, (const bf16_t*)(p.ws + W_OUT), T, DM, DM}; EpiResid e{xres, xres + (size_t)TP * DM, xres, mod + 5 * DM, hb2, p.g_ffn2, mod + 7 * DM, ssq3, 1.0f, 0}; pg8::gemm_phase(lds, g, so, e); } PHASE_END
-    PHASE_BEGIN(8) { so.init(T, 2 * DFF, gridDim.x, blockIdx.x); pg8::Gemm g{hb2, (const bf16_t*)(p.ws + W_UP2), T, 2 * DFF, DM}; EpiSwiglu e{hidden, ssq3, shwu}; pg8::gemm_phase(lds, g, so, e); } PHASE_END
-    PHASE_BEGIN(9) { so.init(T, DM, gridDim.x, blockIdx.x); pg8::Gemm g{hidden, (const bf16_t*)(p.ws + W_DN2), T, DM, DFF}; EpiResid e{xres, xres + (size_t)TP * DM, xres, mod + 8 * DM, nullptr, nullptr, nullptr, nullptr, 0.5f, 0}; pg8::gemm_phase(lds, g, so, e); } PHASE_END
-    PHASE_BEGIN(10) final_norm_phase(xres, p.g_final); PHASE_END
+    PHASE_BEGIN(3) { so.init(TP, DM, gridDim.x, blockIdx.x); pg8::Gemm g{hidden, (const bf16_t*)(p.ws + W_DN1), T, DM, DFF}; EpiResid<1, false> e{p.x_p, p.x_s, nullptr, xr, mod + 2 * DM, hbuf, p.g_mix, mod + 4 * DM, ssq2, 0.5f, 0}; pg8::gemm_phase(lds, g, so, e); } PHASE_END
+    PHASE_BEGIN(4) {
+        if (blockIdx.x < 32) { so.init(TS, DM, 32, blockIdx.x, 256); pg8::Gemm g{hidden, (const bf16_t*)(p.ws + W_DN1), T, DM, DFF}; EpiResid<1, false> e{p.x_p, p.x_s, nullptr, xr, mod + 2 * DM, hbuf, p.g_mix, mod + 4 * DM, ssq2, 0.5f, 0}; pg8::gemm_phase(lds, g, so, e); }
+        else { so.init(TP, DIN, gridDim.x - 32, blockIdx.x - 32); so.range(0, 2 * ((int)gridDim.x - 32)); pg8::Gemm g{hbuf, (const bf16_t*)(p.ws + W_IN), T, DIN, DM}; EpiInproj e{p.ws + W_BIG, p.lb_logits, p.out, ssq2, shwi}; pg8::gemm_phase(lds, g, so, e); }
+    } PHASE_END
+    PHASE_BEGIN(5) {
+        { so.init(TP, DIN, gridDim.x, blockIdx.x); so.range(2 * ((int)gridDim.x - 32), so.nwg); pg8::Gemm g{hbuf, (const bf16_t*)(p.ws + W_IN), T, DIN, DM}; EpiInproj e{p.ws + W_BIG, p.lb_logits, p.out, ssq2, shwi}; pg8::gemm_phase(lds, g, so, e); }
+        { so.init(TS, DIN, gridDim.x, (blockIdx.x + 192) & 255, 256); pg8::Gemm g{hbuf, (const bf16_t*)(p.ws + W_IN), T, DIN, DM}; EpiInproj e{p.ws + W_BIG, p.lb_logits, p.out, ssq2, shwi}; pg8::gemm_phase(lds, g, so, e); }
+    } PHASE_END
+    PHASE_BEGIN(6) mixer_phase_a(p, lds); PHASE_END
+    PHASE_BEGIN(7) mixer_phase_b(p, lds); PHASE_END
+    PHASE_BEGIN(8) { so.init(TP, DM, gridDim.x, blockIdx.x); pg8::Gemm g{hbuf, (const bf16_t*)(p.ws + W_OUT), T, DM, DM}; EpiResid<1, true> e{nullptr, nullptr, xr, xr, mod + 5 * DM, hb2, p.g_ffn2, mod + 7 * DM, ssq3, 1.0f, 0}; pg8::gemm_phase(lds, g, so, e); } PHASE_END
+    PHASE_BEGIN(9) {
+        if (blockIdx.x < 32) { so.init(TS, DM, 32, blockIdx.x, 256); pg8::Gemm g{hbuf, (const bf16_t*)(p.ws + W_OUT), T, DM, DM}; EpiResid<1, true> e{nullptr, nullptr, xr, xr, mod + 5 * DM, hb2, p.g_ffn2, mod + 7 * DM, ssq3, 1.0f, 0}; pg8::gemm_phase(lds, g, so, e); }
+        else { so.init(TP, 2 * DFF, gridDim.x - 32, blockIdx.x - 32); so.range(0, 2 * ((int)gridDim.x - 32)); pg8::Gemm g{hb2, (const bf16_t*)(p.ws + W_UP2), T, 2 * DFF, DM}; EpiSwiglu e{hidden, ssq3, shwu}; pg8::gemm_phase(lds, g, so, e); }
+    } PHASE_END
+    PHASE_BEGIN(10) {
+        { so.init(TP, 2 * DFF, gridDim.x, blockIdx.x); so.range(2 * ((int)gridDim.x - 32), so.nwg); pg8::Gemm g{hb2, (const bf16_t*)(p.ws + W_UP2), T, 2 * DFF, DM}; EpiSwiglu e{hidden, ssq3, shwu}; pg8::gemm_phase(lds, g, so, e); }
+        { so.init(TS, 2 * DFF, gridDim.x, (blockIdx.x + 192) & 255, 256); pg8::Gemm g{hb2, (const bf16_t*)(p.ws + W_UP2), T, 2 * DFF, DM}; EpiSwiglu e{hidden, ssq3, shwu}; pg8::gemm_phase(lds, g, so, e); }
+    } PHASE_END
+    PHASE_BEGIN(11) { so.init(TP, DM, gridDim.x, blockIdx.x); pg8::Gemm g{hidden, (const bf16_t*)(p.ws + W_DN2), TP, DM, DFF}; EpiResid<2, true> e{nullptr, nullptr, xr, nullptr, mod + 8 * DM, hbuf, p.g_final, nullptr, ssq2 + 2 * T, 0.5f, 0}; pg8::gemm_phase(lds, g, so, e); } PHASE_END
+    PHASE_BEGIN(12) {
+        so.init(TS, DM, gridDim.x, blockIdx.x, 256);
+        const int nsamp = so.nwg < (int)gridDim.x ? so.nwg : (int)gridDim.x;
+        if ((int)blockIdx.x < nsamp || nsamp == (int)gridDim.x) { pg8::Gemm g{hidden, (const bf16_t*)(p.ws + W_DN2), T, DM, DFF}; EpiResid<2, true> e{nullptr, nullptr, xr, nullptr, mod + 8 * DM, hbuf, p.g_final, nullptr, ssq2 + 2 * T, 0.5f, 0}; pg8::gemm_phase(lds, g, so, e); }
+        if (nsamp == (int)gridDim.x) final_norm_phase<0>(xres, hbuf, ssq2 + 2 * T, blockIdx.x, gridDim.x);
+        else if ((int)blockIdx.x >= nsamp) final_norm_phase<0>(xres, hbuf, ssq2 + 2 * T, blockIdx.x - nsamp, gridDim.x - nsamp);
+    } PHASE_END
+    PHASE_BEGIN(13) final_norm_phase<1>(xres, hbuf, ssq2 + 2 * T, blockIdx.x, gridDim.x); PHASE_END
 }
 
 extern "C" void kernel_launch(void* const* d_in, const int* in_sizes, int n_in, void* d_out, int out_size, void* d_ws, size_t ws_size, hipStream_t stream) {
@@ -917,6 +1106,7 @@
     const float** pp = (const float**)&p;
     for (int i = 0; i < 22; ++i) pp[i] = (const float*)d_in[i];
     p.out = (float*)d_out; p.ws = (unsigned char*)d_ws;
+    hipMemsetAsync((unsigned char*)d_ws + W_BAR, 0, 16384, stream);
 #if MK_LAUNCHES == 1
     p.ph_lo = 0; p.ph_hi = NPHASE;
     void* args[] = {&p};
```

Measured after the change: 3.416 ms. -13.3%, faster.
